# Optimization experiments

Hardware: AMD Instinct MI355X
Metric: run time of the kernel (lower is better)

Reference implementation:

```python
"""One inference step of a hybrid diffusion / flow-matching backbone (DEPTH layers), run for two request groups with shared weights.

Each layer: adaLN modulation from SiLU(cond) (cond = c for latent tokens, c_ctx for context tokens) ->
pre-RMSNorm -> ONE combined input projection whose columns are partitioned among four parallel mixers
(A: bidirectional chunkwise retention, B: bidirectional RG-LRU after a centred width-4 depthwise conv,
 C: windowed GQA with per-head sink logit + QK-norm + 2-D axial rotary on latents,
 D: bidirectional S5 complex-diagonal SSM + GLU) plus per-branch gate logits -> each branch projected to
D_MODEL -> per-channel sigmoid-gated sum -> one output projection -> gated residual;
then pre-RMSNorm + adaLN -> squared-ReLU MLP -> gated residual.
Context tokens read only context tokens; latent tokens read all context tokens (softmax: context keys in the
same softmax; scans: each direction starts from that direction's final context state).

Inputs:
  x_prompt (BATCH, SEQ, D_MODEL)        context tokens of new requests (group i)
  x_sample (DEC_BATCH, DEC_SEQ, D_MODEL) noisy latent tokens on a GRID_W-wide grid (group ii)
  cache_attn_k, cache_attn_v (DEC_BATCH, DEPTH, PAST_LEN, ATT_KV_HEADS, HEAD_DIM)
  state_ret   (DEC_BATCH, DEPTH, 2, RET_HEADS, RET_DK, RET_DV)   [2 = forward, backward]
  state_lru   (DEC_BATCH, DEPTH, 2, LRU_WIDTH)
  state_ssm_re, state_ssm_im (DEC_BATCH, DEPTH, 2, SSM_GROUPS, SSM_STATE)
  c (DEC_BATCH, D_MODEL), c_ctx (D_MODEL,), then per-layer weights stacked on a leading DEPTH axis.
Outputs (tuple):
  y_prompt (BATCH, SEQ, D_MODEL), y_sample (DEC_BATCH, DEC_SEQ, D_MODEL),
  new_attn_k, new_attn_v (BATCH, DEPTH, SEQ, ATT_KV_HEADS, HEAD_DIM),
  new_ret (BATCH, DEPTH, 2, RET_HEADS, RET_DK, RET_DV), new_lru (BATCH, DEPTH, 2, LRU_WIDTH),
  new_ssm_re, new_ssm_im (BATCH, DEPTH, 2, SSM_GROUPS, SSM_STATE)
"""
import math
import jax, jax.numpy as jnp
from jax import lax
import numpy as np

D_MODEL = 2048
BATCH = 32
SEQ = 256
DEPTH = 4
DEC_BATCH = 8
DEC_SEQ = 2048
PAST_LEN = 256

GRID_W = 64
BLOCK = 128
EPS = 1e-6
NEG_INF = -1e30
RET_HEADS = 4
RET_DK = 128
RET_DV = 128
RET_WIDTH = RET_HEADS * RET_DV
LRU_WIDTH = 512
LRU_BLOCKS = 4
LRU_BLOCK_DIM = LRU_WIDTH // LRU_BLOCKS
CONV_W = 4
CONV_LEFT = 2
LRU_C = 8.0
ATT_Q_HEADS = 4
ATT_KV_HEADS = 2
ATT_GROUP = ATT_Q_HEADS // ATT_KV_HEADS
HEAD_DIM = 128
WINDOW = 128
ROPE_BASE = 10000.0
SSM_WIDTH = 512
SSM_GROUP = 16
SSM_GROUPS = SSM_WIDTH // SSM_GROUP
SSM_STATE = 64
N_BRANCH = 4
BRANCH_WIDTH = 512
D_FF = 4 * D_MODEL
IN_SIZES = (RET_WIDTH, RET_WIDTH, RET_WIDTH, RET_WIDTH, LRU_WIDTH, LRU_WIDTH,
            ATT_Q_HEADS * HEAD_DIM, ATT_KV_HEADS * HEAD_DIM, ATT_KV_HEADS * HEAD_DIM,
            SSM_WIDTH, N_BRANCH * D_MODEL)
IN_TOTAL = 4 * RET_WIDTH + 2 * LRU_WIDTH + (ATT_Q_HEADS + 2 * ATT_KV_HEADS) * HEAD_DIM + SSM_WIDTH + N_BRANCH * D_MODEL


def rms_norm(x, g):
    xf = x.astype(jnp.float32)
    y = xf * lax.rsqrt(jnp.mean(xf * xf, axis=-1, keepdims=True) + EPS)
    return (y * g.astype(jnp.float32)).astype(x.dtype)


def linear_scan(a, b, h0):
    b = b.at[:, 0].add(a[:, 0] * h0)
    def comb(l, r):
        return (l[0] * r[0], r[0] * l[1] + r[1])
    _, h = lax.associative_scan(comb, (a, b), axis=1)
    return h


def retention_scan(q, k, v, log_gamma, s0):
    B_, L = q.shape[:2]
    n = L // BLOCK
    qc = q.reshape(B_, n, BLOCK, RET_HEADS, RET_DK)
    kc = k.reshape(B_, n, BLOCK, RET_HEADS, RET_DK)
    vc = v.reshape(B_, n, BLOCK, RET_HEADS, RET_DV)
    idx = jnp.arange(BLOCK, dtype=jnp.float32)
    rel = idx[:, None] - idx[None, :]
    decay = jnp.where(rel >= 0, jnp.exp(jnp.maximum(rel, 0.0)[None] * log_gamma[:, None, None]), 0.0)
    scores = jnp.einsum('bnihd,bnjhd->bnhij', qc, kc) * decay
    intra = jnp.einsum('bnhij,bnjhe->bnihe', scores, vc)
    w_end = jnp.exp((BLOCK - 1 - idx)[:, None] * log_gamma[None, :])
    kv = jnp.einsum('bnjhd,bnjhe->bnhde', kc * w_end[..., None], vc)
    chunk_decay = jnp.exp(BLOCK * log_gamma)[:, None, None]
    def step(s, kv_n):
        return chunk_decay * s + kv_n, s
    s_last, s_in = lax.scan(step, s0, jnp.moveaxis(kv, 1, 0))
    w_in = jnp.exp((idx + 1)[:, None] * log_gamma[None, :])
    cross = jnp.einsum('bnihd,bnhde->bnihe', qc * w_in[..., None], jnp.moveaxis(s_in, 0, 1))
    return (intra + cross).reshape(B_, L, RET_HEADS, RET_DV), s_last


def retention(q, k, v, g, decay_logit, gn_gain, s0):
    B_, L, _ = q.shape
    f32 = jnp.float32
    q = q.astype(f32).reshape(B_, L, RET_HEADS, RET_DK) * RET_DK ** -0.5
    k = k.astype(f32).reshape(B_, L, RET_HEADS, RET_DK)
    v = v.astype(f32).reshape(B_, L, RET_HEADS, RET_DV)
    log_gamma = -jax.nn.softplus(-decay_logit.astype(f32))
    o_f, s_f = retention_scan(q, k, v, log_gamma[0], s0[:, 0])
    o_b, s_b = retention_scan(jnp.flip(q, 1), jnp.flip(k, 1), jnp.flip(v, 1), log_gamma[1], s0[:, 1])
    o = o_f + jnp.flip(o_b, 1)
    mu = jnp.mean(o, axis=-1, keepdims=True)
    var = jnp.mean(jnp.square(o - mu), axis=-1, keepdims=True)
    o = ((o - mu) * lax.rsqrt(var + EPS)).reshape(B_, L, RET_WIDTH) * gn_gain.astype(f32)
    return jax.nn.silu(g.astype(f32)) * o, jnp.stack([s_f, s_b], axis=1)


def centred_conv(x, w, b):
    L = x.shape[1]
    xp = jnp.pad(x, ((0, 0), (CONV_LEFT, CONV_W - 1 - CONV_LEFT), (0, 0)))
    return sum(xp[:, j:j + L] * w[j] for j in range(CONV_W)) + b


def rglru_scan(x, w_a, b_a, w_x, b_x, lam, h0):
    B_, L, _ = x.shape
    xb = x.reshape(B_, L, LRU_BLOCKS, LRU_BLOCK_DIM)
    r = jax.nn.sigmoid(jnp.einsum('blnd,nde->blne', xb, w_a).reshape(B_, L, LRU_WIDTH) + b_a)
    i = jax.nn.sigmoid(jnp.einsum('blnd,nde->blne', xb, w_x).reshape(B_, L, LRU_WIDTH) + b_x)
    log_a = -LRU_C * r * jax.nn.softplus(-lam.astype(jnp.float32))
    a = jnp.exp(log_a)
    b = jnp.sqrt(-jnp.expm1(2.0 * log_a)) * (i * x)
    return linear_scan(a, b, h0)


def rglru_mixer(x, gate, p, s0):
    xc = centred_conv(x, p['lru_conv_w'], p['lru_conv_b']).astype(jnp.float32)
    outs, finals = [], []
    for d in range(2):
        xd = xc if d == 0 else jnp.flip(xc, 1)
        h = rglru_scan(xd, p['lru_wa'][d], p['lru_ba'][d], p['lru_wx'][d], p['lru_bx'][d], p['lru_lambda'][d], s0[:, d])
        finals.append(h[:, -1])
        outs.append(h if d == 0 else jnp.flip(h, 1))
    y = jax.nn.gelu(gate.astype(jnp.float32)) * (outs[0] + outs[1])
    return y, jnp.stack(finals, axis=1)


def axial_rope(x):
    L = x.shape[1]
    t = jnp.arange(L)
    row = (t // GRID_W).astype(jnp.float32)
    col = (t % GRID_W).astype(jnp.float32)
    n_pairs = HEAD_DIM // 4
    freqs = ROPE_BASE ** (-jnp.arange(n_pairs, dtype=jnp.float32) / n_pairs)
    ang = jnp.concatenate([row[:, None] * freqs, col[:, None] * freqs], axis=-1)
    cos = jnp.cos(ang)[None, :, None, :].astype(x.dtype)
    sin = jnp.sin(ang)[None, :, None, :].astype(x.dtype)
    x1, x2 = x[..., :HEAD_DIM // 2], x[..., HEAD_DIM // 2:]
    return jnp.concatenate([x1 * cos - x2 * sin, x2 * cos + x1 * sin], axis=-1)


def sink_attend(q, k, v, sink, mask):
    s = jnp.einsum('bqkgd,bskd->bkgqs', q, k).astype(jnp.float32) * HEAD_DIM ** -0.5
    if mask is not None:
        s = jnp.where(mask, s, NEG_INF)
    snk = sink.astype(jnp.float32)[None, :, :, None, None]
    m = jnp.maximum(jnp.max(s, axis=-1, keepdims=True), snk)
    pr = jnp.exp(s - m)
    denom = jnp.sum(pr, axis=-1, keepdims=True) + jnp.exp(snk - m)
    return jnp.einsum('bkgqs,bskd->bqkgd', (pr / denom).astype(v.dtype), v)


def context_attention(q, k, v, sink):
    B_, L = q.shape[:2]
    n = L // BLOCK
    qb = jnp.moveaxis(q.reshape(B_, n, BLOCK, ATT_KV_HEADS, ATT_GROUP, HEAD_DIM), 1, 0)
    snk = sink.reshape(ATT_KV_HEADS, ATT_GROUP)
    out = lax.map(lambda qi: sink_attend(qi, k, v, snk, None), qb)
    return jnp.moveaxis(out, 0, 1).reshape(B_, L, ATT_Q_HEADS * HEAD_DIM)


def latent_attention(q, k, v, ck, cv, sink):
    B_, L = q.shape[:2]
    n = L // BLOCK
    P = ck.shape[1]
    qg = q.reshape(B_, L, ATT_KV_HEADS, ATT_GROUP, HEAD_DIM)
    pad = ((0, 0), (BLOCK, BLOCK), (0, 0), (0, 0))
    kp, vp = jnp.pad(k, pad), jnp.pad(v, pad)
    snk = sink.reshape(ATT_KV_HEADS, ATT_GROUP)
    off = jnp.arange(BLOCK)[:, None] - jnp.arange(3 * BLOCK)[None, :] + BLOCK
    ctx_mask = jnp.ones((BLOCK, P), dtype=bool)
    def blk(i):
        start = i * BLOCK
        qi = lax.dynamic_slice_in_dim(qg, start, BLOCK, axis=1)
        ki = lax.dynamic_slice_in_dim(kp, start, 3 * BLOCK, axis=1)
        vi = lax.dynamic_slice_in_dim(vp, start, 3 * BLOCK, axis=1)
        kpos = start - BLOCK + jnp.arange(3 * BLOCK)
        band = (jnp.abs(off) <= WINDOW) & ((kpos >= 0) & (kpos < L))[None, :]
        mask = jnp.concatenate([band, ctx_mask], axis=1)
        return sink_attend(qi, jnp.concatenate([ki, ck], axis=1), jnp.concatenate([vi, cv], axis=1), snk, mask)
    out = lax.map(blk, jnp.arange(n))
    return jnp.moveaxis(out, 0, 1).reshape(B_, L, ATT_Q_HEADS * HEAD_DIM)


def s5_scan(u, a_re, a_im, log_dt, b_re, b_im, c_re, c_im, h0):
    f32 = jnp.float32
    B_, L, _ = u.shape
    lam = lax.complex(a_re.astype(f32), a_im.astype(f32))
    dt = jnp.exp(log_dt.astype(f32))[:, None]
    a_bar = jnp.exp(lam * dt)
    b_bar = ((a_bar - 1.0) / lam)[..., None] * lax.complex(b_re.astype(f32), b_im.astype(f32))
    ug = u.reshape(B_, L, SSM_GROUPS, SSM_GROUP).astype(jnp.complex64)
    bu = jnp.einsum('blgc,gpc->blgp', ug, b_bar)
    a_seq = jnp.broadcast_to(a_bar, (1, L, SSM_GROUPS, SSM_STATE))
    h = linear_scan(a_seq, bu, h0)
    y = jnp.einsum('blgp,gcp->blgc', h, lax.complex(c_re.astype(f32), c_im.astype(f32))).real
    return y.reshape(B_, L, SSM_WIDTH), h[:, -1]


def s5_mixer(u, p, s0):
    f32 = jnp.float32
    uf = u.astype(f32)
    outs, finals = [], []
    for d in range(2):
        ud = uf if d == 0 else jnp.flip(uf, 1)
        y, hl = s5_scan(ud, p['ssm_a_re'][d], p['ssm_a_im'][d], p['ssm_log_dt'][d], p['ssm_b_re'][d],
                        p['ssm_b_im'][d], p['ssm_c_re'][d], p['ssm_c_im'][d], s0[:, d])
        finals.append(hl)
        outs.append(y if d == 0 else jnp.flip(y, 1))
    y = jax.nn.gelu(outs[0] + outs[1] + p['ssm_d'].astype(f32) * uf)
    out = y * jax.nn.sigmoid(y @ p['ssm_w_glu'].astype(f32) + p['ssm_b_glu'].astype(f32))
    return out, jnp.stack(finals, axis=1)


def token_mixers(h, p, ctx_cache):
    f32 = jnp.float32
    B_, L, _ = h.shape
    is_ctx = ctx_cache is None
    offs = [int(o) for o in np.cumsum(IN_SIZES)[:-1]]
    rq, rk, rv, rg, lx, lgate, aq, ak, av, su, gates = jnp.split(h @ p['w_in'], offs, axis=-1)
    if is_ctx:
        s_ret0 = jnp.zeros((B_, 2, RET_HEADS, RET_DK, RET_DV), f32)
        s_lru0 = jnp.zeros((B_, 2, LRU_WIDTH), f32)
        s_ssm0 = jnp.zeros((B_, 2, SSM_GROUPS, SSM_STATE), jnp.complex64)
    else:
        ck, cv, s_ret0, s_lru0, s_re0, s_im0 = ctx_cache
        s_ret0 = s_ret0.astype(f32)
        s_lru0 = s_lru0.astype(f32)
        s_ssm0 = lax.complex(s_re0.astype(f32), s_im0.astype(f32))
    o_ret, s_ret = retention(rq, rk, rv, rg, p['ret_decay_logit'], p['ret_gn'], s_ret0)
    o_lru, s_lru = rglru_mixer(lx, lgate, p, s_lru0)
    q = rms_norm(aq.reshape(B_, L, ATT_Q_HEADS, HEAD_DIM), p['att_q_norm'])
    k = rms_norm(ak.reshape(B_, L, ATT_KV_HEADS, HEAD_DIM), p['att_k_norm'])
    v = av.reshape(B_, L, ATT_KV_HEADS, HEAD_DIM)
    if is_ctx:
        o_att = context_attention(q, k, v, p['att_sink'])
    else:
        o_att = latent_attention(axial_rope(q), axial_rope(k), v, ck.astype(k.dtype), cv.astype(v.dtype), p['att_sink'])
    o_ssm, s_ssm = s5_mixer(su, p, s_ssm0)
    g = gates.reshape(B_, L, N_BRANCH, D_MODEL)
    merged = 0.0
    for n_b, o_b in enumerate((o_ret, o_lru, o_att, o_ssm)):
        merged = merged + jax.nn.sigmoid(g[:, :, n_b]) * (o_b.astype(h.dtype) @ p['w_br'][n_b])
    out = merged @ p['w_out']
    if is_ctx:
        return out, (k, v, s_ret, s_lru, s_ssm.real, s_ssm.imag)
    return out, None


def trunk_layer(x, cond, p, ctx_cache):
    mod = jax.nn.silu(cond) @ p['w_mod'] + p['b_mod']
    sh1, sc1, g1, sh2, sc2, g2 = jnp.split(mod[:, None, :], 6, axis=-1)
    h = rms_norm(x, p['norm1']) * (1.0 + sc1) + sh1
    out, st = token_mixers(h, p, ctx_cache)
    x = x + g1 * out
    h = rms_norm(x, p['norm2']) * (1.0 + sc2) + sh2
    f = jnp.square(jax.nn.relu(h @ p['w_ff1'])) @ p['w_ff2']
    return x + g2 * f, st


def setup_inputs(seed: int = 0) -> dict:
    key = jax.random.key(seed)
    keys = iter(jax.random.split(key, 64))
    f32 = jnp.float32
    def nrm(shape, scale):
        return jax.random.normal(next(keys), shape, f32) * scale
    def unif(shape, lo, hi):
        return jax.random.uniform(next(keys), shape, f32, lo, hi)
    gam = 1.0 - 2.0 ** (-5.0 - jnp.arange(RET_HEADS, dtype=f32))
    a0 = unif((DEPTH, 2, LRU_WIDTH), 0.9, 0.999)
    return {
        'x_prompt': nrm((BATCH, SEQ, D_MODEL), 1.0),
        'x_sample': nrm((DEC_BATCH, DEC_SEQ, D_MODEL), 1.0),
        'cache_attn_k': nrm((DEC_BATCH, DEPTH, PAST_LEN, ATT_KV_HEADS, HEAD_DIM), 1.0),
        'cache_attn_v': nrm((DEC_BATCH, DEPTH, PAST_LEN, ATT_KV_HEADS, HEAD_DIM), 1.0),
        'state_ret': nrm((DEC_BATCH, DEPTH, 2, RET_HEADS, RET_DK, RET_DV), 1.0),
        'state_lru': nrm((DEC_BATCH, DEPTH, 2, LRU_WIDTH), 0.5),
        'state_ssm_re': nrm((DEC_BATCH, DEPTH, 2, SSM_GROUPS, SSM_STATE), 0.1),
        'state_ssm_im': nrm((DEC_BATCH, DEPTH, 2, SSM_GROUPS, SSM_STATE), 0.1),
        'c': nrm((DEC_BATCH, D_MODEL), 1.0),
        'c_ctx': nrm((D_MODEL,), 1.0),
        'w_mod': nrm((DEPTH, D_MODEL, 6 * D_MODEL), 0.5 * D_MODEL ** -0.5),
        'b_mod': nrm((DEPTH, 6 * D_MODEL), 0.02),
        'norm1': 1.0 + nrm((DEPTH, D_MODEL), 0.02),
        'w_in': nrm((DEPTH, D_MODEL, IN_TOTAL), D_MODEL ** -0.5),
        'ret_decay_logit': jnp.log(gam / (1.0 - gam)) + nrm((DEPTH, 2, RET_HEADS), 0.1),
        'ret_gn': 1.0 + nrm((DEPTH, RET_WIDTH), 0.02),
        'lru_conv_w': nrm((DEPTH, CONV_W, LRU_WIDTH), CONV_W ** -0.5),
        'lru_conv_b': nrm((DEPTH, LRU_WIDTH), 0.02),
        'lru_wa': nrm((DEPTH, 2, LRU_BLOCKS, LRU_BLOCK_DIM, LRU_BLOCK_DIM), LRU_BLOCK_DIM ** -0.5),
        'lru_ba': nrm((DEPTH, 2, LRU_WIDTH), 0.02),
        'lru_wx': nrm((DEPTH, 2, LRU_BLOCKS, LRU_BLOCK_DIM, LRU_BLOCK_DIM), LRU_BLOCK_DIM ** -0.5),
        'lru_bx': nrm((DEPTH, 2, LRU_WIDTH), 0.02),
        'lru_lambda': jnp.log(a0 / (1.0 - a0)),
        'att_q_norm': 1.0 + nrm((DEPTH, HEAD_DIM), 0.02),
        'att_k_norm': 1.0 + nrm((DEPTH, HEAD_DIM), 0.02),
        'att_sink': nrm((DEPTH, ATT_Q_HEADS), 0.5),
        'ssm_a_re': -0.5 + nrm((DEPTH, 2, SSM_GROUPS, SSM_STATE), 0.01),
        'ssm_a_im': math.pi * jnp.arange(SSM_STATE, dtype=f32) + nrm((DEPTH, 2, SSM_GROUPS, SSM_STATE), 0.01),
        'ssm_log_dt': unif((DEPTH, 2, SSM_GROUPS), math.log(1e-3), math.log(1e-1)),
        'ssm_b_re': nrm((DEPTH, 2, SSM_GROUPS, SSM_STATE, SSM_GROUP), (2 * SSM_GROUP) ** -0.5),
        'ssm_b_im': nrm((DEPTH, 2, SSM_GROUPS, SSM_STATE, SSM_GROUP), (2 * SSM_GROUP) ** -0.5),
        'ssm_c_re': nrm((DEPTH, 2, SSM_GROUPS, SSM_GROUP, SSM_STATE), SSM_STATE ** -0.5),
        'ssm_c_im': nrm((DEPTH, 2, SSM_GROUPS, SSM_GROUP, SSM_STATE), SSM_STATE ** -0.5),
        'ssm_d': nrm((DEPTH, SSM_WIDTH), 1.0),
        'ssm_w_glu': nrm((DEPTH, SSM_WIDTH, SSM_WIDTH), SSM_WIDTH ** -0.5),
        'ssm_b_glu': nrm((DEPTH, SSM_WIDTH), 0.02),
        'w_br': nrm((DEPTH, N_BRANCH, BRANCH_WIDTH, D_MODEL), BRANCH_WIDTH ** -0.5),
        'w_out': nrm((DEPTH, D_MODEL, D_MODEL), D_MODEL ** -0.5),
        'norm2': 1.0 + nrm((DEPTH, D_MODEL), 0.02),
        'w_ff1': nrm((DEPTH, D_MODEL, D_FF), D_MODEL ** -0.5),
        'w_ff2': nrm((DEPTH, D_FF, D_MODEL), D_FF ** -0.5),
    }


def reference(x_prompt, x_sample, cache_attn_k, cache_attn_v, state_ret, state_lru, state_ssm_re, state_ssm_im,
              c, c_ctx, w_mod, b_mod, norm1, w_in, ret_decay_logit, ret_gn, lru_conv_w, lru_conv_b,
              lru_wa, lru_ba, lru_wx, lru_bx, lru_lambda, att_q_norm, att_k_norm, att_sink,
              ssm_a_re, ssm_a_im, ssm_log_dt, ssm_b_re, ssm_b_im, ssm_c_re, ssm_c_im, ssm_d,
              ssm_w_glu, ssm_b_glu, w_br, w_out, norm2, w_ff1, w_ff2):
    y_prompt, y_sample = x_prompt, x_sample
    cond_ctx = c_ctx[None, :]
    ks, vs, rets, lrus, sres, sims = [], [], [], [], [], []
    for l in range(DEPTH):
        p = {
            'w_mod': w_mod[l], 'b_mod': b_mod[l], 'norm1': norm1[l], 'w_in': w_in[l],
            'ret_decay_logit': ret_decay_logit[l], 'ret_gn': ret_gn[l],
            'lru_conv_w': lru_conv_w[l], 'lru_conv_b': lru_conv_b[l], 'lru_wa': lru_wa[l], 'lru_ba': lru_ba[l],
            'lru_wx': lru_wx[l], 'lru_bx': lru_bx[l], 'lru_lambda': lru_lambda[l],
            'att_q_norm': att_q_norm[l], 'att_k_norm': att_k_norm[l], 'att_sink': att_sink[l],
            'ssm_a_re': ssm_a_re[l], 'ssm_a_im': ssm_a_im[l], 'ssm_log_dt': ssm_log_dt[l],
            'ssm_b_re': ssm_b_re[l], 'ssm_b_im': ssm_b_im[l], 'ssm_c_re': ssm_c_re[l], 'ssm_c_im': ssm_c_im[l],
            'ssm_d': ssm_d[l], 'ssm_w_glu': ssm_w_glu[l], 'ssm_b_glu': ssm_b_glu[l],
            'w_br': w_br[l], 'w_out': w_out[l], 'norm2': norm2[l], 'w_ff1': w_ff1[l], 'w_ff2': w_ff2[l],
        }
        y_prompt, st = trunk_layer(y_prompt, cond_ctx, p, None)
        ks.append(st[0]); vs.append(st[1]); rets.append(st[2]); lrus.append(st[3]); sres.append(st[4]); sims.append(st[5])
        cache_l = (cache_attn_k[:, l], cache_attn_v[:, l], state_ret[:, l], state_lru[:, l],
                   state_ssm_re[:, l], state_ssm_im[:, l])
        y_sample, _ = trunk_layer(y_sample, c, p, cache_l)
    new_attn_k = jnp.stack(ks, axis=1)
    new_attn_v = jnp.stack(vs, axis=1)
    new_ret = jnp.stack(rets, axis=1)
    new_lru = jnp.stack(lrus, axis=1)
    new_ssm_re = jnp.stack(sres, axis=1)
    new_ssm_im = jnp.stack(sims, axis=1)
    return (y_prompt, y_sample, new_attn_k, new_attn_v, new_ret, new_lru, new_ssm_re, new_ssm_im)
```

## Files before the change

kernel.hip:

```cpp
#include <hip/hip_runtime.h>
#include <cstdio>
#include <cstdint>

#define LAS __attribute__((address_space(3)))
typedef unsigned short bf16_t;
typedef short bf16x8 __attribute__((ext_vector_type(8)));
typedef short s16x4 __attribute__((ext_vector_type(4)));
typedef float f32x4 __attribute__((ext_vector_type(4)));
typedef float f32x2 __attribute__((ext_vector_type(2)));
typedef unsigned u32x4 __attribute__((ext_vector_type(4)));
typedef unsigned u32x2 __attribute__((ext_vector_type(2)));

namespace pg8 {
constexpr int BM = 256, BK = 64, HALF = 128, HTB = HALF * BK * 2, STAGE_BYTES = 8 * HTB, NXCD = 8, WGM = 8;
__host__ __device__ __forceinline__ int lds_byte(int r, int c) { const int st = (r >> 4) * 2 + (c >> 5), rr = r & 15, cc = c & 31, ob = rr * 64 + cc * 2; return st * 1024 + (ob ^ (((ob >> 9) & 1) << 5)); }
__host__ __device__ __forceinline__ void stage_rc(int b, int& R, int& C) { const int st = b / 1024, sb = b % 1024, swz = sb ^ (((sb >> 9) & 1) << 5); R = (st >> 1) * 16 + swz / 64; C = (st & 1) * 32 + (swz % 64) / 2; }
__host__ __device__ __forceinline__ int perm32(int rho) { const int n = rho >> 4, i = rho & 15; return 8 * (i >> 2) + 4 * n + (i & 3); }
struct Unit { int pm, pn; };
struct Gemm { const bf16_t* A; const bf16_t* Bt; int M, N, K, lda, ldb, a_shift, a_mask, a_gstride; };
struct StaticOrder {
    int nM, nN, nwg, G, c;
    __host__ __device__ void init(int M, int N, int G_, int c_) { nM = M / BM; nN = N / BM; nwg = nM * nN; G = G_; c = c_; }
    __host__ __device__ bool next(int i, Unit& u) const {
        const long L = (long)i * G + c; if (L >= nwg) return false;
        int wgid = (int)L; { const int q = nwg / NXCD, r = nwg % NXCD, xcd = wgid % NXCD, off = wgid / NXCD; wgid = (xcd < r ? xcd * (q + 1) : r * (q + 1) + (xcd - r) * q) + off; }
        const int nig = WGM * nN, gid = wgid / nig, fm = gid * WGM, gsz = (nM - fm) < WGM ? (nM - fm) : WGM;
        u.pm = fm + ((wgid % nig) % gsz); u.pn = (wgid % nig) / gsz; return true;
    }
};
__device__ __forceinline__ unsigned cvt_pk_bf16(float lo, float hi) { unsigned r; asm volatile("v_cvt_pk_bf16_f32 %0, %1, %2" : "=v"(r) : "v"(lo), "v"(hi)); return r; }

template <class Epi>
__device__ __forceinline__ void gemm_phase(LAS unsigned char* lds, const Gemm g, const StaticOrder& S, const Epi& E) {
    int tid = threadIdx.x; asm volatile("" : "+v"(tid)); const int wid = __builtin_amdgcn_readfirstlane(tid >> 6), lane = tid & 63, wr = wid >> 2, wc = wid & 3, fr = lane & 15, fq = lane >> 4;
    int K_ = g.K; asm volatile("" : "+s"(K_)); const int K = K_, nt = K / BK;
    unsigned voffA[2], voffB[2];
#pragma unroll
    for (int i = 0; i < 2; ++i) { int R, C; stage_rc(tid * 16 + i * 8192, R, C); const int Rb = Epi::PERM ? ((R & ~31) + perm32(R & 31)) : R;
        voffA[i] = (unsigned)(R * g.lda + C) * 2u; voffB[i] = (unsigned)(Rb * g.ldb + C) * 2u; }
    const size_t kstep = (size_t)(BK * 2);
    const size_t hsA = (size_t)HALF * g.lda * 2, hsB = (size_t)HALF * g.ldb * 2;
    const unsigned ldsw = (unsigned)wid * 1024u;
    const int aoff = lds_byte(wr * 64 + fr, fq * 8), boff = lds_byte(wc * 32 + fr, fq * 8);
#define PG8_SA(b, h) (((b) * 2 + (h)) * HTB)
#define PG8_SB(b, h) ((4 + (b) * 2 + (h)) * HTB)
#define PG8_STAGE(bufoff, gbase, voff) do { _Pragma("unroll") for (int _i = 0; _i < 2; ++_i) \
        __builtin_amdgcn_global_load_lds((const unsigned*)((const char*)(gbase) + (voff)[_i]), (LAS unsigned*)(lds + (bufoff) + ldsw + _i * 8192), 16, 0, 0); } while (0)
#define PG8_LDA(dst, b, h) do { _Pragma("unroll") for (int m = 0; m < 4; ++m) _Pragma("unroll") for (int k = 0; k < 2; ++k) dst[m][k] = *(const LAS bf16x8*)(lds + PG8_SA(b, h) + aoff + m * 2048 + k * 1024); } while (0)
#define PG8_LDB(dst, b, h) do { _Pragma("unroll") for (int n = 0; n < 2; ++n) _Pragma("unroll") for (int k = 0; k < 2; ++k) dst[n][k] = *(const LAS bf16x8*)(lds + PG8_SB(b, h) + boff + n * 2048 + k * 1024); } while (0)
#define PG8_MMA(ai, bj, At, Bt) do { __builtin_amdgcn_s_setprio(1); _Pragma("unroll") for (int m = 0; m < 4; ++m) _Pragma("unroll") for (int n = 0; n < 2; ++n) _Pragma("unroll") for (int k = 0; k < 2; ++k) \
        acc[ai][bj][m][n] = __builtin_amdgcn_mfma_f32_16x16x32_bf16(Bt[n][k], At[m][k], acc[ai][bj][m][n], 0, 0, 0); __builtin_amdgcn_s_setprio(0); } while (0)
#define PG8_WAIT_V(n) asm volatile("s_waitcnt vmcnt(" #n ")" ::: "memory")
#define PG8_WAIT_L(n) asm volatile("s_waitcnt lgkmcnt(" #n ")" ::: "memory")
#define PG8_BAR __builtin_amdgcn_s_barrier()
#define PG8_SCHED __builtin_amdgcn_sched_barrier(0)
#define PG8_UA(u) ((const char*)g.A + (size_t)(u).pm * 2 * hsA + (size_t)((((u).pn >> g.a_shift) & g.a_mask) * g.a_gstride) * 2)
#define PG8_UB(u) ((const char*)g.Bt + (size_t)(u).pn * 2 * hsB)
    Unit cur, nxt; int ui = 0;
    if (!S.next(0, cur)) return;
    f32x4 acc[2][2][4][2];
#pragma unroll
    for (int a = 0; a < 2; ++a)
#pragma unroll
        for (int b = 0; b < 2; ++b)
#pragma unroll
            for (int m = 0; m < 4; ++m)
#pragma unroll
                for (int n = 0; n < 2; ++n) acc[a][b][m][n] = (f32x4){0.f, 0.f, 0.f, 0.f};
    bf16x8 At[4][2], B0[2][2], B1[2][2];
    const char* cA = PG8_UA(cur); const char* cB = PG8_UB(cur);
    PG8_STAGE(PG8_SB(0, 0), cB, voffB); PG8_STAGE(PG8_SB(0, 1), cB + hsB, voffB); PG8_STAGE(PG8_SA(0, 0), cA, voffA); PG8_STAGE(PG8_SA(0, 1), cA + hsA, voffA);
    if (wr == 1) PG8_BAR;
    PG8_WAIT_V(2); PG8_BAR;
    PG8_STAGE(PG8_SB(1, 0), cB + kstep, voffB); PG8_STAGE(PG8_SA(1, 0), cA + kstep, voffA); PG8_STAGE(PG8_SB(1, 1), cB + hsB + kstep, voffB);
    PG8_WAIT_V(6); PG8_BAR;
    for (;;) {
        const bool has_next = S.next(ui + 1, nxt);
        const char* nA = has_next ? PG8_UA(nxt) : cA; const char* nB = has_next ? PG8_UB(nxt) : cB;
        for (int t = 0; t < nt; t += 2) {
            const bool last = (t == nt - 2);
            const char* a1 = cA + (size_t)(t + 1) * kstep;
            const char* a2 = last ? nA : cA + (size_t)(t + 2) * kstep; const char* b2 = last ? nB : cB + (size_t)(t + 2) * kstep;
            const char* a3 = a2 + kstep; const char* b3 = b2 + kstep;
            PG8_LDB(B0, 0, 0); PG8_LDB(B1, 0, 1); PG8_SCHED; PG8_LDA(At, 0, 0); PG8_STAGE(PG8_SA(1, 1), a1 + hsA, voffA);
            PG8_WAIT_V(8); PG8_WAIT_L(0); PG8_BAR; PG8_MMA(0, 0, At, B0); PG8_MMA(0, 1, At, B1); PG8_BAR; PG8_SCHED;
            PG8_LDA(At, 0, 1); PG8_STAGE(PG8_SB(0, 0), b2, voffB); PG8_STAGE(PG8_SB(0, 1), b2 + hsB, voffB); PG8_STAGE(PG8_SA(0, 0), a2, voffA);
            PG8_WAIT_V(8); PG8_WAIT_L(0); PG8_BAR; PG8_MMA(1, 0, At, B0); PG8_MMA(1, 1, At, B1); PG8_BAR; PG8_SCHED;
            PG8_LDB(B0, 1, 0); PG8_LDB(B1, 1, 1); PG8_SCHED; PG8_LDA(At, 1, 0); PG8_STAGE(PG8_SA(0, 1), a2 + hsA, voffA);
            PG8_WAIT_V(8); PG8_WAIT_L(0); PG8_BAR; PG8_MMA(0, 0, At, B0); PG8_MMA(0, 1, At, B1); PG8_BAR; PG8_SCHED;
            PG8_LDA(At, 1, 1); PG8_STAGE(PG8_SB(1, 0), b3, voffB); PG8_STAGE(PG8_SB(1, 1), b3 + hsB, voffB); PG8_STAGE(PG8_SA(1, 0), a3, voffA);
            PG8_WAIT_V(8); PG8_WAIT_L(0); PG8_BAR; PG8_MMA(1, 0, At, B0); PG8_MMA(1, 1, At, B1); PG8_BAR; PG8_SCHED;
        }
        if (wr == 0) PG8_BAR;
        E(acc, cur, wr, wc, fr, fq);
        if (!has_next) break;
#pragma unroll
        for (int a = 0; a < 2; ++a)
#pragma unroll
            for (int b = 0; b < 2; ++b)
#pragma unroll
                for (int m = 0; m < 4; ++m)
#pragma unroll
                    for (int n = 0; n < 2; ++n) acc[a][b][m][n] = (f32x4){0.f, 0.f, 0.f, 0.f};
        cur = nxt; cA = nA; cB = nB; ++ui;
        if (wr == 1) PG8_BAR;
    }
    PG8_WAIT_V(0);
    PG8_BAR;
#undef PG8_SA
#undef PG8_SB
#undef PG8_STAGE
#undef PG8_LDA
#undef PG8_LDB
#undef PG8_MMA
#undef PG8_WAIT_V
#undef PG8_WAIT_L
#undef PG8_BAR
#undef PG8_SCHED
#undef PG8_UA
#undef PG8_UB
}
}
#define XB_TMO      128
#define XB_XCNT(j)  (256  + 64 * (j))
#define XB_XSUB(j)  (1280 + 64 * (j))
#define XB_XGEN(j)  (2304 + 64 * (j))
#define XB_TOP      3328
#define XB_TOPGEN   3392
#define XCD_BAR_WORDS 3456
#define XB_SPIN_CAP (1u << 18)

__device__ __forceinline__ unsigned xb_ld(unsigned* p)              { return __hip_atomic_load(p, __ATOMIC_RELAXED, __HIP_MEMORY_SCOPE_AGENT); }
__device__ __forceinline__ unsigned xb_add(unsigned* p, unsigned v) { return __hip_atomic_fetch_add(p, v, __ATOMIC_RELAXED, __HIP_MEMORY_SCOPE_AGENT); }
__device__ __forceinline__ unsigned xb_xcc_id() { return (unsigned)__builtin_amdgcn_s_getreg((3 << 11) | 20) & 0xFu; }
#define XB_SPIN(cond, bar) do { unsigned _sp = 0; while (cond) { __builtin_amdgcn_s_sleep(1); \
    if ((++_sp & 255u) == 0u) { if (xb_ld(&(bar)[XB_TMO])) break; if (_sp > XB_SPIN_CAP) { atomicAdd(&(bar)[XB_TMO], 1u); break; } } } } while (0)

struct XcdBarrier {
    unsigned* bar; unsigned x;
    volatile LAS unsigned* st;
};

__device__ __forceinline__ XcdBarrier xcd_barrier_post(unsigned* bar, volatile LAS unsigned* st) {
    XcdBarrier b; b.bar = bar; b.x = xb_xcc_id(); b.st = st;
    if (threadIdx.x == 0) (void)xb_add(&bar[XB_XCNT(b.x)], 1u);
    return b;
}
__device__ __forceinline__ void xcd_barrier_complete(unsigned* bar, unsigned x, unsigned& nloc, unsigned& nx) {
    const unsigned G = gridDim.x * gridDim.y * gridDim.z;
    unsigned sum, cnt, mine, sp = 0u;
    for (;;) {
        sum = 0u; cnt = 0u; mine = 0u;
#pragma unroll
        for (unsigned j = 0; j < 16; ++j) { const unsigned c = xb_ld(&bar[XB_XCNT(j)]); sum += c; cnt += (c > 0u) ? 1u : 0u; mine = (j == x) ? c : mine; }
        if (sum == G) break;
        __builtin_amdgcn_s_sleep(1);
        if ((++sp & 255u) == 0u) { if (xb_ld(&bar[XB_TMO])) break; if (sp > XB_SPIN_CAP) { atomicAdd(&bar[XB_TMO], 1u); break; } }
    }
    nloc = mine > 0u ? mine : 1u; nx = cnt > 0u ? cnt : 1u;
}

__device__ __forceinline__ void xcd_barrier(const XcdBarrier& b) {
    asm volatile("s_waitcnt vmcnt(0)" ::: "memory");
    __syncthreads();
    if (threadIdx.x == 0) {
        unsigned* bar = b.bar;
        __builtin_amdgcn_s_waitcnt(0);
        unsigned nloc = b.st[0], nx = b.st[1];
        if (nloc == 0u) { xcd_barrier_complete(bar, b.x, nloc, nx); b.st[0] = nloc; b.st[1] = nx; }
        const unsigned old = xb_add(&bar[XB_XSUB(b.x)], 1u);
        const unsigned gen = old / nloc;
        if (old + 1u == (gen + 1u) * nloc) {
            __builtin_amdgcn_fence(__ATOMIC_RELEASE, "agent");
            asm volatile("s_waitcnt vmcnt(0)" ::: "memory");
            const unsigned og = xb_add(&bar[XB_TOP], 1u);
            const unsigned tg = og / nx;
            if (og + 1u == (tg + 1u) * nx) xb_add(&bar[XB_TOPGEN], 1u);
            else XB_SPIN(xb_ld(&bar[XB_TOPGEN]) == tg, bar);
            __builtin_amdgcn_fence(__ATOMIC_ACQUIRE, "agent");
            xb_add(&bar[XB_XGEN(b.x)], 1u);
            asm volatile("s_waitcnt vmcnt(0)" ::: "memory");
        } else {
            XB_SPIN(xb_ld(&bar[XB_XGEN(b.x)]) == gen, bar);
            __builtin_amdgcn_fence(__ATOMIC_ACQUIRE, "agent");
            asm volatile("s_waitcnt vmcnt(0)" ::: "memory");
        }
    }
    __syncthreads();
}

constexpr int D = 2048, MCTX = 8192, MLAT = 16384, MTOK = 24576, DEPTH = 4, DFF = 8192;
constexpr int NPROJ = 4608;
constexpr int C_RQ = 0, C_RK = 512, C_RV = 1024, C_RG = 1536, C_LX = 2048, C_LG = 2560, C_AQ = 3072, C_AK = 3584, C_AV = 3840, C_SU = 4096;
constexpr int NCHUNK16 = MTOK / 16;
constexpr int NCHUNK128 = MTOK / 128;
constexpr float EPS = 1e-6f, LOG2E = 1.4426950408889634f;
enum { I_XP = 0, I_XS, I_CK, I_CV, I_SRET, I_SLRU, I_SSRE, I_SSIM, I_C, I_CCTX, I_WMOD, I_BMOD, I_NORM1, I_WIN, I_RDEC, I_RGN, I_LCW, I_LCB, I_LWA, I_LBA, I_LWX, I_LBX, I_LLAM,
       I_QN, I_KN, I_SINK, I_SARE, I_SAIM, I_SLDT, I_SBRE, I_SBIM, I_SCRE, I_SCIM, I_SD, I_SWGLU, I_SBGLU, I_WBR, I_WOUT, I_NORM2, I_WFF1, I_WFF2, N_IN };
constexpr size_t O_YP = 0, O_YS = 16777216, O_NK = 50331648, O_NV = 58720256, O_NRET = 67108864, O_NLRU = 83886080, O_NSRE = 84017152, O_NSIM = 84541440, O_END = 85065728;
constexpr size_t MiB = 1u << 20;
constexpr size_t WS_CTL = 0, CTL_ZERO_BYTES = 1 * MiB;
constexpr size_t WS_MOD = 1 * MiB;
constexpr size_t WS_A16 = 3 * MiB;
constexpr size_t WS_SPV = WS_A16 + 512 * 1024;
constexpr size_t WS_SSMK = 4 * MiB;
constexpr size_t WS_SSMC = 20 * MiB;
constexpr size_t WS_SSMB = 36 * MiB;
constexpr size_t WS_WGLU = 52 * MiB;
constexpr size_t WS_WLRU = 54 * MiB;
constexpr size_t WS_WIN1 = 62 * MiB;
constexpr size_t WS_WGATE = 134 * MiB;
constexpr size_t WS_WBR = 262 * MiB;
constexpr size_t WS_WOUT = 294 * MiB;
constexpr size_t WS_WFF1 = 326 * MiB;
constexpr size_t WS_WFF2 = 454 * MiB;
constexpr size_t WS_H = 582 * MiB;
constexpr size_t WS_PROJ = 678 * MiB;
constexpr size_t WS_O = 894 * MiB;
constexpr size_t WS_P = 990 * MiB;
constexpr size_t WS_MG = 1374 * MiB;
constexpr size_t WS_XB = 1470 * MiB;
constexpr size_t WS_END = 1566 * MiB;
constexpr size_t WS_XC = WS_P;
constexpr size_t WS_LA = WS_XC + 24 * MiB;
constexpr size_t WS_LB = WS_LA + 48 * MiB;
constexpr size_t WS_HF = WS_LB + 48 * MiB;
constexpr size_t WS_YS = WS_HF + 48 * MiB;
constexpr size_t WS_BU = WS_YS + 24 * MiB;
constexpr size_t WS_HS = WS_BU + 48 * MiB;
constexpr size_t WS_KV = WS_HS + 24 * MiB;
constexpr size_t WS_SIN = WS_KV + 96 * MiB;
static_assert(WS_SIN + 48 * MiB <= WS_XB, "mixer temporaries fit");
constexpr int CW_BAR = 4096;
constexpr int LDS_BYTES = 147456, LDS_MISC = 143360;

typedef const float* fptr_t;
typedef __attribute__((address_space(4))) const fptr_t* tab_t;
__device__ __forceinline__ tab_t in_tab() { tab_t t = (tab_t)__builtin_amdgcn_kernarg_segment_ptr(); asm volatile("" : "+s"(t)); return t; }
#define INP(i) (in_tab()[i])
__device__ __forceinline__ float bf2f(unsigned short b) { return __uint_as_float(((unsigned)b) << 16); }
__device__ __forceinline__ float bflo(unsigned w) { return __uint_as_float(w << 16); }
__device__ __forceinline__ float bfhi(unsigned w) { return __uint_as_float(w & 0xffff0000u); }
__device__ __forceinline__ unsigned pk2(float lo, float hi) { return pg8::cvt_pk_bf16(lo, hi); }
__device__ __forceinline__ bf16x8 pack8(const f32x4 a, const f32x4 b) { u32x4 w; w.x = pk2(a[0], a[1]); w.y = pk2(a[2], a[3]); w.z = pk2(b[0], b[1]); w.w = pk2(b[2], b[3]); return __builtin_bit_cast(bf16x8, w); }
__device__ __forceinline__ float sigmoidf_(float x) { return __builtin_amdgcn_rcpf(1.0f + __builtin_amdgcn_exp2f(-x * LOG2E)); }
__device__ __forceinline__ float siluf_(float x) { return x * sigmoidf_(x); }
__device__ __forceinline__ float gelu_tanh(float x) {
    const float u = 0.7978845608028654f * (x + 0.044715f * x * x * x); return x * sigmoidf_(2.0f * u); }
__device__ __forceinline__ f32x4 mfma16(bf16x8 a, bf16x8 b, f32x4 c) { return __builtin_amdgcn_mfma_f32_16x16x32_bf16(a, b, c, 0, 0, 0); }
__device__ __forceinline__ bf16x8 frag_tr(const LAS unsigned char* img, int ldb, int klo, int khi, int n0, int lane) {
    const int q = (lane & 15) >> 2, p = lane & 3;
    const s16x4 lo = __builtin_amdgcn_ds_read_tr16_b64_v4i16((LAS s16x4*)(img + (klo + q) * ldb + (n0 + 4 * p) * 2));
    const s16x4 hi = __builtin_amdgcn_ds_read_tr16_b64_v4i16((LAS s16x4*)(img + (khi + q) * ldb + (n0 + 4 * p) * 2));
    return __builtin_shufflevector(lo, hi, 0, 1, 2, 3, 4, 5, 6, 7);
}
template <int R> __device__ __forceinline__ void stage_rows(LAS unsigned char* img, int ldl, const bf16_t* src, size_t ldg, int tid) {
#pragma unroll
    for (int c = tid; c < R * 16; c += 512) { const int row = c >> 4, ch = c & 15; *(LAS u32x4*)(img + row * ldl + ch * 16) = *(const u32x4*)(src + (size_t)row * ldg + ch * 8); }
}
__device__ __forceinline__ int mod_row(int pm) { return pm < 32 ? 0 : 1 + ((pm - 32) >> 3); }

struct EpiStore {
    static constexpr bool PERM = true;
    bf16_t* O; int ldc; int relu2; int dry;
    __device__ __forceinline__ void operator()(const f32x4 (&acc)[2][2][4][2], const pg8::Unit& u, int wr, int wc, int fr, int fq) const {
        const int row0 = u.pm * 256 + wr * 64 + fr, col0 = u.pn * 256 + wc * 32 + 8 * fq;
#pragma unroll
        for (int ai = 0; ai < 2; ++ai)
#pragma unroll
            for (int m = 0; m < 4; ++m) { bf16_t* rowp = O + (size_t)(row0 + ai * 128 + m * 16) * ldc + col0;
#pragma unroll
                for (int bj = 0; bj < 2; ++bj) { f32x4 v0 = acc[ai][bj][m][0], v1 = acc[ai][bj][m][1];
                    if (relu2) {
#pragma unroll
                        for (int j = 0; j < 4; ++j) { const float a = fmaxf(v0[j], 0.f), b = fmaxf(v1[j], 0.f); v0[j] = a * a; v1[j] = b * b; } }
                    u32x4 w; w.x = pk2(v0[0], v0[1]); w.y = pk2(v0[2], v0[3]); w.z = pk2(v1[0], v1[1]); w.w = pk2(v1[2], v1[3]);
                    if (dry) asm volatile("" :: "v"(w)); else *(u32x4*)(rowp + bj * 128) = w; } }
    }
};
struct EpiResid {
    static constexpr bool PERM = true;
    const bf16_t* Xi; bf16_t* Xo; float* Xf; const float* gmod; int dry;
    __device__ __forceinline__ void operator()(const f32x4 (&acc)[2][2][4][2], const pg8::Unit& u, int wr, int wc, int fr, int fq) const {
        const int row0 = u.pm * 256 + wr * 64 + fr, col0 = u.pn * 256 + wc * 32 + 8 * fq;
        const float* gp = gmod + (size_t)mod_row(u.pm) * 12288 + col0;
        f32x4 gv[2][2];
#pragma unroll
        for (int bj = 0; bj < 2; ++bj)
#pragma unroll
            for (int n = 0; n < 2; ++n) gv[bj][n] = *(const f32x4*)(gp + bj * 128 + n * 4);
#pragma unroll
        for (int ai = 0; ai < 2; ++ai)
#pragma unroll
            for (int m = 0; m < 4; ++m) { const size_t ro = (size_t)(row0 + ai * 128 + m * 16) * D + col0;
#pragma unroll
                for (int bj = 0; bj < 2; ++bj) { const size_t o = ro + bj * 128;
                    if (dry) { const f32x4 t_ = gv[bj][0] * acc[ai][bj][m][0] + gv[bj][1] * acc[ai][bj][m][1]; asm volatile("" :: "v"(t_)); continue; }
                    const u32x4 xw = *(const u32x4*)(Xi + o);
                    f32x4 v0 = (f32x4){bflo(xw.x), bfhi(xw.x), bflo(xw.y), bfhi(xw.y)} + gv[bj][0] * acc[ai][bj][m][0];
                    f32x4 v1 = (f32x4){bflo(xw.z), bfhi(xw.z), bflo(xw.w), bfhi(xw.w)} + gv[bj][1] * acc[ai][bj][m][1];
                    if (Xf) { *(f32x4*)(Xf + o) = v0; *(f32x4*)(Xf + o + 4) = v1; }
                    else { u32x4 w; w.x = pk2(v0[0], v0[1]); w.y = pk2(v0[2], v0[3]); w.z = pk2(v1[0], v1[1]); w.w = pk2(v1[2], v1[3]); *(u32x4*)(Xo + o) = w; } } }
    }
};
struct EpiGate {
    static constexpr bool PERM = false;
    const bf16_t* P; bf16_t* MG;
    __device__ __forceinline__ void operator()(const f32x4 (&acc)[2][2][4][2], const pg8::Unit& u, int wr, int wc, int fr, int fq) const {
        const int row0 = u.pm * 256 + wr * 64 + fr, ch0 = u.pn * 64 + wc * 16 + 4 * fq;
#pragma unroll
        for (int ai = 0; ai < 2; ++ai)
#pragma unroll
            for (int m = 0; m < 4; ++m) { const size_t row = (size_t)(row0 + ai * 128 + m * 16);
                f32x4 s = (f32x4){0.f, 0.f, 0.f, 0.f};
#pragma unroll
                for (int b = 0; b < 4; ++b) { const u32x2 pw = *(const u32x2*)(P + row * 8192 + b * 2048 + ch0); const f32x4 a = acc[ai][b >> 1][m][b & 1];
                    s[0] += sigmoidf_(a[0]) * bflo(pw.x); s[1] += sigmoidf_(a[1]) * bfhi(pw.x); s[2] += sigmoidf_(a[2]) * bflo(pw.y); s[3] += sigmoidf_(a[3]) * bfhi(pw.y); }
                u32x2 w; w.x = pk2(s[0], s[1]); w.y = pk2(s[2], s[3]); *(u32x2*)(MG + row * D + ch0) = w; }
    }
};
struct EpiLru {
    static constexpr bool PERM = true;
    const bf16_t* XC; bf16_t* LA; bf16_t* LB; const float* ba; const float* bx; const float* lam;
    __device__ __forceinline__ void operator()(const f32x4 (&acc)[2][2][4][2], const pg8::Unit& u, int wr, int wc, int fr, int fq) const {
        const int row0 = u.pm * 256 + wr * 64 + fr, d = u.pn >> 2;
#pragma unroll
        for (int n = 0; n < 2; ++n) { const int ch0 = (u.pn & 3) * 128 + wc * 32 + 8 * fq + 4 * n;
            const f32x4 bav = *(const f32x4*)(ba + d * 512 + ch0), bxv = *(const f32x4*)(bx + d * 512 + ch0), spv = *(const f32x4*)(lam + d * 512 + ch0);
#pragma unroll
            for (int ai = 0; ai < 2; ++ai)
#pragma unroll
                for (int m = 0; m < 4; ++m) { const size_t row = (size_t)(row0 + ai * 128 + m * 16);
                    const u32x2 xw = *(const u32x2*)(XC + row * 512 + ch0);
                    const f32x4 xv = (f32x4){bflo(xw.x), bfhi(xw.x), bflo(xw.y), bfhi(xw.y)};
                    f32x4 la, lb;
#pragma unroll
                    for (int e = 0; e < 4; ++e) { const float r = sigmoidf_(acc[ai][0][m][n][e] + bav[e]), ig = sigmoidf_(acc[ai][1][m][n][e] + bxv[e]);
                        const float l2 = r * spv[e], a = __builtin_amdgcn_exp2f(l2); la[e] = l2; lb[e] = sqrtf(fmaxf(1.0f - a * a, 0.f)) * ig * xv[e]; }
                    u32x2 w; w.x = pk2(la[0], la[1]); w.y = pk2(la[2], la[3]); *(u32x2*)(LA + row * 1024 + d * 512 + ch0) = w;
                    w.x = pk2(lb[0], lb[1]); w.y = pk2(lb[2], lb[3]); *(u32x2*)(LB + row * 1024 + d * 512 + ch0) = w; } }
    }
};
struct EpiGlu {
    static constexpr bool PERM = true;
    const bf16_t* YS; bf16_t* O; const float* bg;
    __device__ __forceinline__ void operator()(const f32x4 (&acc)[2][2][4][2], const pg8::Unit& u, int wr, int wc, int fr, int fq) const {
        const int row0 = u.pm * 256 + wr * 64 + fr, col0 = u.pn * 256 + wc * 32 + 8 * fq;
#pragma unroll
        for (int ai = 0; ai < 2; ++ai)
#pragma unroll
            for (int m = 0; m < 4; ++m) { const size_t row = (size_t)(row0 + ai * 128 + m * 16);
#pragma unroll
                for (int bj = 0; bj < 2; ++bj) { const int col = col0 + bj * 128;
                    const u32x4 yw = *(const u32x4*)(YS + row * 512 + col);
                    const float yv[8] = {bflo(yw.x), bfhi(yw.x), bflo(yw.y), bfhi(yw.y), bflo(yw.z), bfhi(yw.z), bflo(yw.w), bfhi(yw.w)};
                    float o[8];
#pragma unroll
                    for (int e = 0; e < 8; ++e) o[e] = yv[e] * sigmoidf_(acc[ai][bj][m][e >> 2][e & 3] + bg[col + e]);
                    u32x4 w; w.x = pk2(o[0], o[1]); w.y = pk2(o[2], o[3]); w.z = pk2(o[4], o[5]); w.w = pk2(o[6], o[7]);
                    *(u32x4*)(O + row * D + 1536 + col) = w; } }
    }
};

template <int MODE> __device__ __forceinline__ int src_col(int n_out, int coloff) {
    if (MODE == 0) return coloff + n_out;
    const int pn = n_out >> 8, c = n_out & 255, b = 2 * (c >> 7) + ((c >> 4) & 1), chl = 16 * ((c >> 5) & 3) + (c & 15);
    return coloff + b * 2048 + pn * 64 + chl;
}
template <int MODE> __device__ __forceinline__ void tr_item(const float* W, int ldsrc, int coloff, int K, bf16_t* WT, int row_off, int nblk, LAS float* scr, int item, int lane) {
    const int kb = item / nblk, nb = item % nblk, k0 = 64 * kb, n0 = 32 * nb;
    const int col = src_col<MODE>(n0 + (lane & 31), coloff);
#pragma unroll
    for (int i = 0; i < 32; ++i) { const int kk = 2 * i + (lane >> 5); scr[kk * 33 + (lane & 31)] = W[(size_t)(k0 + kk) * ldsrc + col]; }
    asm volatile("s_waitcnt lgkmcnt(0)" ::: "memory");
    const int c = lane & 7;
#pragma unroll
    for (int j = 0; j < 4; ++j) { const int n = (lane >> 3) + 8 * j; const LAS float* s = scr + (8 * c) * 33 + n;
        u32x4 o; o.x = pk2(s[0 * 33], s[1 * 33]); o.y = pk2(s[2 * 33], s[3 * 33]); o.z = pk2(s[4 * 33], s[5 * 33]); o.w = pk2(s[6 * 33], s[7 * 33]);
        *(u32x4*)(WT + (size_t)(row_off + n0 + n) * K + k0 + 8 * c) = o; }
    asm volatile("s_waitcnt lgkmcnt(0)" ::: "memory");
}
__device__ __forceinline__ void prologue_weights(tab_t in, unsigned char* ws, LAS unsigned char* lds, int gw, int NGW, int wave, int lane) {
    LAS float* scr = (LAS float*)(lds + wave * 16384);
    constexpr int I1 = 32 * 144, I2 = 32 * 256, I3 = 8 * 64, I4 = 32 * 64, I5 = 32 * 256, I6 = 128 * 64, I7 = 8 * 16;
    constexpr int PER = I1 + I2 + 4 * I3 + I4 + I5 + I6 + I7;
    for (int it = gw; it < DEPTH * PER; it += NGW) {
        const int l = it / PER; int r = it % PER;
        if (r < I1) { tr_item<0>(in[I_WIN] + (size_t)l * 2048 * 12800, 12800, 0, 2048, (bf16_t*)(ws + WS_WIN1) + (size_t)l * 4608 * 2048, 0, 144, scr, r, lane); continue; } r -= I1;
        if (r < I2) { tr_item<1>(in[I_WIN] + (size_t)l * 2048 * 12800, 12800, 4608, 2048, (bf16_t*)(ws + WS_WGATE) + (size_t)l * 8192 * 2048, 0, 256, scr, r, lane); continue; } r -= I2;
        if (r < 4 * I3) { const int b = r / I3; tr_item<0>(in[I_WBR] + (size_t)(l * 4 + b) * 512 * 2048, 2048, 0, 512, (bf16_t*)(ws + WS_WBR) + (size_t)l * 8192 * 512, b * 2048, 64, scr, r % I3, lane); continue; } r -= 4 * I3;
        if (r < I4) { tr_item<0>(in[I_WOUT] + (size_t)l * 2048 * 2048, 2048, 0, 2048, (bf16_t*)(ws + WS_WOUT) + (size_t)l * 2048 * 2048, 0, 64, scr, r, lane); continue; } r -= I4;
        if (r < I5) { tr_item<0>(in[I_WFF1] + (size_t)l * 2048 * 8192, 8192, 0, 2048, (bf16_t*)(ws + WS_WFF1) + (size_t)l * 8192 * 2048, 0, 256, scr, r, lane); continue; } r -= I5;
        if (r < I6) { tr_item<0>(in[I_WFF2] + (size_t)l * 8192 * 2048, 2048, 0, 8192, (bf16_t*)(ws + WS_WFF2) + (size_t)l * 2048 * 8192, 0, 64, scr, r, lane); continue; } r -= I6;
        tr_item<0>(in[I_SWGLU] + (size_t)l * 512 * 512, 512, 0, 512, (bf16_t*)(ws + WS_WGLU) + (size_t)l * 512 * 512, 0, 16, scr, r, lane);
    }
}
__device__ __forceinline__ void prologue_lru_w(tab_t in, unsigned char* ws, int gtid, int NT) {
    bf16_t* WL = (bf16_t*)(ws + WS_WLRU);
    for (int idx = gtid; idx < DEPTH * 2048 * 16; idx += NT) {
        const int kc = idx & 15, rr = (idx >> 4) & 2047, l = idx >> 15;
        const int pn = rr >> 8, d = pn >> 2, nb = pn & 3, c = rr & 255, gate = c >> 7, cc = c & 127;
        const float* src = (gate ? in[I_LWX] : in[I_LWA]) + ((size_t)((l * 2 + d) * 4 + nb) * 128 + kc * 8) * 128 + cc;
        u32x4 o; o.x = pk2(src[0], src[128]); o.y = pk2(src[256], src[384]); o.z = pk2(src[512], src[640]); o.w = pk2(src[768], src[896]);
        *(u32x4*)(WL + ((size_t)l * 2048 + rr) * 128 + kc * 8) = o;
    }
    for (int idx = gtid; idx < DEPTH * 1024; idx += NT) ((float*)(ws + WS_SPV))[idx] = -8.0f * LOG2E * log1pf(__expf(-in[I_LLAM][idx]));
}
__device__ __forceinline__ void prologue_mod(tab_t in, unsigned char* ws, LAS unsigned char* lds, int bid, int G, int tid, int wave, int lane) {
    LAS float* sc = (LAS float*)lds;
    LAS float* red = (LAS float*)(lds + 73728);
    for (int i = tid; i < 9 * 2048; i += 512) { const int r = i >> 11, k = i & 2047; const float v = r == 0 ? in[I_CCTX][k] : in[I_C][(r - 1) * 2048 + k]; sc[i] = siluf_(v); }
    __syncthreads();
    float* MOD = (float*)(ws + WS_MOD);
    for (int it = bid; it < DEPTH * 192; it += G) {
        const int l = it / 192, cb = it % 192, col = cb * 64 + lane, kbase = wave * 256;
        const float* w = in[I_WMOD] + ((size_t)l * 2048 + kbase) * 12288 + col;
        float acc[9];
#pragma unroll
        for (int r = 0; r < 9; ++r) acc[r] = 0.f;
#pragma unroll 4
        for (int k = 0; k < 256; k += 4) {
            const float w0 = w[(size_t)k * 12288], w1 = w[(size_t)(k + 1) * 12288], w2 = w[(size_t)(k + 2) * 12288], w3 = w[(size_t)(k + 3) * 12288];
#pragma unroll
            for (int r = 0; r < 9; ++r) { const f32x4 s4 = *(const LAS f32x4*)(sc + r * 2048 + kbase + k); acc[r] += s4[0] * w0 + s4[1] * w1 + s4[2] * w2 + s4[3] * w3; }
        }
#pragma unroll
        for (int r = 0; r < 9; ++r) red[(wave * 9 + r) * 64 + lane] = acc[r];
        __syncthreads();
        for (int i = tid; i < 576; i += 512) { const int r = i >> 6, cl = i & 63; float s = in[I_BMOD][l * 12288 + cb * 64 + cl];
#pragma unroll
            for (int w8 = 0; w8 < 8; ++w8) s += red[(w8 * 9 + r) * 64 + cl];
            MOD[(size_t)(l * 9 + r) * 12288 + cb * 64 + cl] = s; }
        __syncthreads();
    }
}
__device__ __forceinline__ void cpow(float are, float aim, float dt, float tau, float& re, float& im) {
    const float mag = __expf(are * dt * tau); float rev = aim * dt * tau * 0.15915494309189535f; rev -= rintf(rev);
    re = mag * __builtin_amdgcn_cosf(rev); im = mag * __builtin_amdgcn_sinf(rev);
}
__device__ __forceinline__ void prologue_ssm(tab_t in, unsigned char* ws, LAS unsigned char* lds, int bid, int G, int tid) {
    LAS float* pw = (LAS float*)lds;
    LAS float* bb = pw + 2 * 17 * 64 * 2;
    LAS float* cc = bb + 2 * 64 * 16 * 2;
    LAS float* kf = cc + 2 * 16 * 64 * 2;
    LAS float* cf = kf + 2 * 16 * 256;
    for (int un = bid; un < DEPTH * 32; un += G) {
        const int l = un >> 5, g = un & 31;
        __syncthreads();
        if (tid < 128) { const int d = tid >> 6, p = tid & 63; const int ix = ((l * 2 + d) * 32 + g) * 64 + p;
            const float are = in[I_SARE][ix], aim = in[I_SAIM][ix], dt = __expf(in[I_SLDT][(l * 2 + d) * 32 + g]);
            for (int tau = 0; tau <= 16; ++tau) { float re, im; cpow(are, aim, dt, (float)tau, re, im); pw[((d * 17 + tau) * 64 + p) * 2] = re; pw[((d * 17 + tau) * 64 + p) * 2 + 1] = im;
                if (tau == 16) { float* A16 = (float*)(ws + WS_A16); A16[ix * 2] = re; A16[ix * 2 + 1] = im; }
                if (tau == 1) { const float zr = re - 1.0f, zi = im, den = 1.0f / (are * are + aim * aim); cf[(d * 64 + p) * 2] = (zr * are + zi * aim) * den; cf[(d * 64 + p) * 2 + 1] = (zi * are - zr * aim) * den; } }
        }
        __syncthreads();
        for (int i = tid; i < 2048; i += 512) { const int d = i >> 10, p = (i >> 4) & 63, c = i & 15;
            const size_t bix = ((size_t)((l * 2 + d) * 32 + g) * 64 + p) * 16 + c; const float br = in[I_SBRE][bix], bi = in[I_SBIM][bix], fr = cf[(d * 64 + p) * 2], fi = cf[(d * 64 + p) * 2 + 1];
            bb[i * 2] = fr * br - fi * bi; bb[i * 2 + 1] = fr * bi + fi * br;
            const int c2 = (i >> 6) & 15, p2 = i & 63; const size_t cix = ((size_t)((l * 2 + d) * 32 + g) * 16 + c2) * 64 + p2;
            cc[i * 2] = in[I_SCRE][cix]; cc[i * 2 + 1] = in[I_SCIM][cix]; }
        __syncthreads();
        for (int i = tid; i < 8192; i += 512) { const int d = i >> 12, tau = (i >> 8) & 15, c = (i >> 4) & 15, c2 = i & 15; float s = 0.f;
            for (int p = 0; p < 64; ++p) { const float cr = cc[((d * 16 + c) * 64 + p) * 2], ci = cc[((d * 16 + c) * 64 + p) * 2 + 1], ar = pw[((d * 17 + tau) * 64 + p) * 2], ai = pw[((d * 17 + tau) * 64 + p) * 2 + 1];
                const float wr = cr * ar - ci * ai, wi = cr * ai + ci * ar; s += wr * bb[((d * 64 + p) * 16 + c2) * 2] - wi * bb[((d * 64 + p) * 16 + c2) * 2 + 1]; }
            kf[i] = s; }
        __syncthreads();
        bf16_t* KM = (bf16_t*)(ws + WS_SSMK) + (size_t)(l * 32 + g) * 65536;
        bf16_t* CM = (bf16_t*)(ws + WS_SSMC) + (size_t)(l * 32 + g) * 65536;
        bf16_t* BMp = (bf16_t*)(ws + WS_SSMB) + (size_t)(l * 32 + g) * 65536;
        for (int i = tid; i < 32768; i += 512) {
            const int row = i >> 7, col = (i & 127) * 2;
            float v[2], w[2], z[2];
#pragma unroll
            for (int e = 0; e < 2; ++e) { const int cl = col + e;
                { const int t = row >> 4, c = row & 15, s = cl >> 4, c2 = cl & 15; float x = 0.f;
                  if (s <= t) x += kf[(0 * 16 + (t - s)) * 256 + c * 16 + c2];
                  if (s >= t) x += kf[(1 * 16 + (s - t)) * 256 + c * 16 + c2];
                  if (s == t && c == c2) x += in[I_SD][l * 512 + g * 16 + c];
                  v[e] = x; }
                { const int t = row >> 4, c = row & 15, d = cl >> 7, im = (cl >> 6) & 1, p = cl & 63, tau = d == 0 ? t + 1 : 16 - t;
                  const float cr = cc[((d * 16 + c) * 64 + p) * 2], ci = cc[((d * 16 + c) * 64 + p) * 2 + 1], ar = pw[((d * 17 + tau) * 64 + p) * 2], ai = pw[((d * 17 + tau) * 64 + p) * 2 + 1];
                  w[e] = im ? -(cr * ai + ci * ar) : (cr * ar - ci * ai); }
                { const int d = row >> 7, im = (row >> 6) & 1, p = row & 63, s = cl >> 4, c2 = cl & 15, tau = d == 0 ? 15 - s : s;
                  const float ar = pw[((d * 17 + tau) * 64 + p) * 2], ai = pw[((d * 17 + tau) * 64 + p) * 2 + 1], br = bb[((d * 64 + p) * 16 + c2) * 2], bi = bb[((d * 64 + p) * 16 + c2) * 2 + 1];
                  z[e] = im ? (ar * bi + ai * br) : (ar * br - ai * bi); } }
            *(unsigned*)(KM + (size_t)row * 256 + col) = pk2(v[0], v[1]);
            *(unsigned*)(CM + (size_t)row * 256 + col) = pk2(w[0], w[1]);
            *(unsigned*)(BMp + (size_t)row * 256 + col) = pk2(z[0], z[1]);
        }
    }
    __syncthreads();
}
__device__ __forceinline__ void norm_phase(const float* xp, const float* xs, bf16_t* XB, bool first, const float* gain, const float* modl, int sh_idx, int sc_idx, bf16_t* H, int gw, int NGW, int lane) {
    for (int row = gw; row < MTOK; row += NGW) {
        f32x4 v[8]; float ss = 0.f;
        if (first) { const float* src = row < MCTX ? xp + (size_t)row * D : xs + (size_t)(row - MCTX) * D;
#pragma unroll
            for (int j = 0; j < 4; ++j) { v[2 * j] = *(const f32x4*)(src + 8 * (lane + 64 * j)); v[2 * j + 1] = *(const f32x4*)(src + 8 * (lane + 64 * j) + 4); }
#pragma unroll
            for (int j = 0; j < 4; ++j) { u32x4 w; w.x = pk2(v[2 * j][0], v[2 * j][1]); w.y = pk2(v[2 * j][2], v[2 * j][3]); w.z = pk2(v[2 * j + 1][0], v[2 * j + 1][1]); w.w = pk2(v[2 * j + 1][2], v[2 * j + 1][3]);
                *(u32x4*)(XB + (size_t)row * D + 8 * (lane + 64 * j)) = w;
                v[2 * j] = (f32x4){bflo(w.x), bfhi(w.x), bflo(w.y), bfhi(w.y)}; v[2 * j + 1] = (f32x4){bflo(w.z), bfhi(w.z), bflo(w.w), bfhi(w.w)}; } }
        else {
#pragma unroll
            for (int j = 0; j < 4; ++j) { const u32x4 w = *(const u32x4*)(XB + (size_t)row * D + 8 * (lane + 64 * j));
                v[2 * j] = (f32x4){bflo(w.x), bfhi(w.x), bflo(w.y), bfhi(w.y)}; v[2 * j + 1] = (f32x4){bflo(w.z), bfhi(w.z), bflo(w.w), bfhi(w.w)}; } }
#pragma unroll
        for (int j = 0; j < 8; ++j) ss += (v[j][0] * v[j][0] + v[j][1] * v[j][1]) + (v[j][2] * v[j][2] + v[j][3] * v[j][3]);
#pragma unroll
        for (int o = 1; o < 64; o <<= 1) ss += __shfl_xor(ss, o);
        const float rstd = rsqrtf(ss * (1.0f / D) + EPS);
        const int r = row < MCTX ? 0 : 1 + ((row - MCTX) >> 11);
        const float* mp = modl + (size_t)r * 12288;
#pragma unroll
        for (int j = 0; j < 4; ++j) { const int col = 8 * (lane + 64 * j); u32x4 w;
#pragma unroll
            for (int h2 = 0; h2 < 2; ++h2) { const int c4 = col + 4 * h2;
                const f32x4 g4 = *(const f32x4*)(gain + c4), sc4 = *(const f32x4*)(mp + sc_idx * 2048 + c4), sh4 = *(const f32x4*)(mp + sh_idx * 2048 + c4);
                const f32x4 y = v[2 * j + h2] * rstd * g4 * (sc4 + 1.0f) + sh4;
                if (h2 == 0) { w.x = pk2(y[0], y[1]); w.y = pk2(y[2], y[3]); } else { w.z = pk2(y[0], y[1]); w.w = pk2(y[2], y[3]); } }
            *(u32x4*)(H + (size_t)row * D + col) = w; }
    }
}

__device__ __forceinline__ void m1_attn_prep(bf16_t* PROJ, const float* qn, const float* kn, float* out, int l, int gtid, int NT) {
    for (int idx = gtid; idx < MTOK * 128; idx += NT) {
        const int part = idx & 15, hs = (idx >> 4) & 7, row = idx >> 7; const bool ctx = row < MCTX;
        if (hs >= 6 && !ctx) continue;
        const int col = (hs < 4 ? C_AQ + hs * 128 : hs < 6 ? C_AK + (hs - 4) * 128 : C_AV + (hs - 6) * 128) + part * 8;
        bf16_t* p = PROJ + (size_t)row * NPROJ + col;
        const u32x4 w = *(const u32x4*)p;
        float x[8] = {bflo(w.x), bfhi(w.x), bflo(w.y), bfhi(w.y), bflo(w.z), bfhi(w.z), bflo(w.w), bfhi(w.w)};
        if (hs >= 6) { float* o = out + O_NV + ((size_t)((row >> 8) * 4 + l) * 256 + (row & 255)) * 256 + (hs - 6) * 128 + part * 8;
            *(f32x4*)o = (f32x4){x[0], x[1], x[2], x[3]}; *(f32x4*)(o + 4) = (f32x4){x[4], x[5], x[6], x[7]}; continue; }
        float ss = 0.f;
#pragma unroll
        for (int e = 0; e < 8; ++e) ss += x[e] * x[e];
        ss += __shfl_xor(ss, 1); ss += __shfl_xor(ss, 2); ss += __shfl_xor(ss, 4); ss += __shfl_xor(ss, 8);
        const float rstd = rsqrtf(ss * (1.0f / 128.0f) + EPS);
        const float* gn = (hs < 4 ? qn : kn) + part * 8;
#pragma unroll
        for (int e = 0; e < 8; ++e) x[e] = x[e] * rstd * gn[e];
        if (ctx) { if (hs >= 4) { float* o = out + O_NK + ((size_t)((row >> 8) * 4 + l) * 256 + (row & 255)) * 256 + (hs - 4) * 128 + part * 8;
                *(f32x4*)o = (f32x4){x[0], x[1], x[2], x[3]}; *(f32x4*)(o + 4) = (f32x4){x[4], x[5], x[6], x[7]}; } }
        else { const int t = (row - MCTX) & 2047; const float rp = (float)(t >> 6), cp = (float)(t & 63);
#pragma unroll
            for (int e = 0; e < 8; ++e) { const float other = __shfl_xor(x[e], 8); const int i = (part & 7) * 8 + e; const float pos = i < 32 ? rp : cp;
                float rev = pos * __builtin_amdgcn_exp2f(-(float)(i & 31) * 0.41524101186092029f) * 0.15915494309189535f; rev -= rintf(rev);
                const float cs = __builtin_amdgcn_cosf(rev), sn = __builtin_amdgcn_sinf(rev);
                x[e] = part < 8 ? x[e] * cs - other * sn : x[e] * cs + other * sn; } }
        u32x4 o; o.x = pk2(x[0], x[1]); o.y = pk2(x[2], x[3]); o.z = pk2(x[4], x[5]); o.w = pk2(x[6], x[7]);
        *(u32x4*)p = o;
    }
}
__device__ __forceinline__ void m1_lru_conv(const bf16_t* PROJ, bf16_t* XC, const float* cw, const float* cb, int gtid, int NT) {
    for (int idx = gtid; idx < MTOK * 64; idx += NT) {
        const int row = idx >> 6, c8 = (idx & 63) * 8;
        const int t = row < MCTX ? (row & 255) : ((row - MCTX) & 2047), L = row < MCTX ? 256 : 2048;
        float a[8];
#pragma unroll
        for (int e = 0; e < 8; ++e) a[e] = cb[c8 + e];
#pragma unroll
        for (int j = 0; j < 4; ++j) { const int tt = t - 2 + j;
            if (tt >= 0 && tt < L) { const u32x4 w = *(const u32x4*)(PROJ + (size_t)(row - 2 + j) * NPROJ + C_LX + c8);
                const float x[8] = {bflo(w.x), bfhi(w.x), bflo(w.y), bfhi(w.y), bflo(w.z), bfhi(w.z), bflo(w.w), bfhi(w.w)};
#pragma unroll
                for (int e = 0; e < 8; ++e) a[e] += cw[j * 512 + c8 + e] * x[e]; } }
        u32x4 o; o.x = pk2(a[0], a[1]); o.y = pk2(a[2], a[3]); o.z = pk2(a[4], a[5]); o.w = pk2(a[6], a[7]);
        *(u32x4*)(XC + (size_t)row * 512 + c8) = o;
    }
}
__device__ __forceinline__ void m1_ssm_bu(const bf16_t* PROJ, const bf16_t* BMl, float* BU, int unit, int wave, int lane) {
    const int g = unit >> 3, bt0 = (unit & 7) * 12, fr = lane & 15, G4 = lane >> 4;
    const bf16_t* BMg = BMl + (size_t)g * 65536;
    bf16x8 af[2][8];
#pragma unroll
    for (int qi = 0; qi < 2; ++qi)
#pragma unroll
        for (int ks = 0; ks < 8; ++ks) af[qi][ks] = *(const bf16x8*)(BMg + (size_t)((2 * wave + qi) * 16 + fr) * 256 + ks * 32 + G4 * 8);
    for (int bt = bt0; bt < bt0 + 12; ++bt) {
        const int chunk = bt * 16 + fr;
        const bf16_t* up = PROJ + (size_t)(chunk * 16 + (G4 >> 1)) * NPROJ + C_SU + 16 * g + 8 * (G4 & 1);
        f32x4 acc[2] = {(f32x4){0.f, 0.f, 0.f, 0.f}, (f32x4){0.f, 0.f, 0.f, 0.f}};
#pragma unroll
        for (int ks = 0; ks < 8; ++ks) { const bf16x8 b = *(const bf16x8*)(up + (size_t)(2 * ks) * NPROJ);
            acc[0] = mfma16(af[0][ks], b, acc[0]); acc[1] = mfma16(af[1][ks], b, acc[1]); }
#pragma unroll
        for (int qi = 0; qi < 2; ++qi) *(f32x4*)(BU + ((size_t)g * NCHUNK16 + chunk) * 256 + (2 * wave + qi) * 16 + 4 * G4) = acc[qi];
    }
}
__device__ __forceinline__ float ret_log2gamma(float logit) { return -log1pf(__expf(-logit)) * LOG2E; }
__device__ __forceinline__ void m1_ret_kv(const bf16_t* PROJ, float* KV, const float* decl, LAS unsigned char* lds, int unit, int tid, int wave, int lane) {
    const int cn = unit >> 2, hh = unit & 3, fr = lane & 15, G4 = lane >> 4;
    LAS unsigned char* Ks = lds; LAS unsigned char* Vf = lds + 128 * 288; LAS unsigned char* Vb = lds + 2 * 128 * 288;
    const float lgf = ret_log2gamma(decl[hh]), lgb = ret_log2gamma(decl[4 + hh]);
    const size_t row0 = (size_t)cn * 128;
    __syncthreads();
    stage_rows<128>(Ks, 288, PROJ + row0 * NPROJ + C_RK + hh * 128, NPROJ, tid);
#pragma unroll
    for (int c = tid; c < 128 * 16; c += 512) { const int j = c >> 4, ch = c & 15; const u32x4 w = *(const u32x4*)(PROJ + (row0 + j) * NPROJ + C_RV + hh * 128 + ch * 8);
        const float wf = __builtin_amdgcn_exp2f((float)(127 - j) * lgf), wb = __builtin_amdgcn_exp2f((float)j * lgb);
        const float x[8] = {bflo(w.x), bfhi(w.x), bflo(w.y), bfhi(w.y), bflo(w.z), bfhi(w.z), bflo(w.w), bfhi(w.w)};
        u32x4 o; o.x = pk2(x[0] * wf, x[1] * wf); o.y = pk2(x[2] * wf, x[3] * wf); o.z = pk2(x[4] * wf, x[5] * wf); o.w = pk2(x[6] * wf, x[7] * wf);
        *(LAS u32x4*)(Vf + j * 288 + ch * 16) = o;
        o.x = pk2(x[0] * wb, x[1] * wb); o.y = pk2(x[2] * wb, x[3] * wb); o.z = pk2(x[4] * wb, x[5] * wb); o.w = pk2(x[6] * wb, x[7] * wb);
        *(LAS u32x4*)(Vb + j * 288 + ch * 16) = o; }
    __syncthreads();
    f32x4 af[8], ab[8];
#pragma unroll
    for (int nt = 0; nt < 8; ++nt) { af[nt] = (f32x4){0.f, 0.f, 0.f, 0.f}; ab[nt] = (f32x4){0.f, 0.f, 0.f, 0.f}; }
#pragma unroll
    for (int ks = 0; ks < 4; ++ks) {
        const bf16x8 a = frag_tr(Ks, 288, 32 * ks + 8 * G4, 32 * ks + 8 * G4 + 4, 16 * wave, lane);
#pragma unroll
        for (int nt = 0; nt < 8; ++nt) { const bf16x8 bf = frag_tr(Vf, 288, 32 * ks + 8 * G4, 32 * ks + 8 * G4 + 4, 16 * nt, lane), bb = frag_tr(Vb, 288, 32 * ks + 8 * G4, 32 * ks + 8 * G4 + 4, 16 * nt, lane);
            af[nt] = mfma16(a, bf, af[nt]); ab[nt] = mfma16(a, bb, ab[nt]); }
    }
    float* base = KV + (size_t)((cn * 4 + hh) * 2) * 16384;
#pragma unroll
    for (int nt = 0; nt < 8; ++nt) { *(f32x4*)(base + (size_t)(16 * nt + fr) * 128 + 16 * wave + 4 * G4) = af[nt]; *(f32x4*)(base + 16384 + (size_t)(16 * nt + fr) * 128 + 16 * wave + 4 * G4) = ab[nt]; }
}

__device__ __forceinline__ void m2_attn_unit(const bf16_t* PROJ, const float* ck, const float* cv, bf16_t* O, const float* sink, LAS unsigned char* lds, int u, int l, int tid, int wave, int lane) {
    const int fr = lane & 15, G4 = lane >> 4;
    const bool lat = u >= 256; int seq, kvh, qb; size_t rbase;
    if (!lat) { seq = u >> 3; kvh = (u >> 2) & 1; qb = u & 3; rbase = (size_t)seq * 256; }
    else { const int v = u - 256; seq = v >> 6; kvh = (v >> 5) & 1; qb = v & 31; rbase = (size_t)MCTX + (size_t)seq * 2048; }
    const int head = 2 * kvh + (wave >> 2), qq = (wave & 3) * 16 + fr;
    LAS unsigned char* Ks = lds; LAS unsigned char* Vs = lds + 64 * 272;
    bf16x8 qf[4];
    { const bf16_t* qp = PROJ + (rbase + qb * 64 + qq) * NPROJ + C_AQ + head * 128 + G4 * 8;
#pragma unroll
      for (int ks = 0; ks < 4; ++ks) qf[ks] = *(const bf16x8*)(qp + ks * 32); }
    float mrun = sink[head] * LOG2E, lsum = G4 == 0 ? 1.0f : 0.0f;
    f32x4 oacc[8];
#pragma unroll
    for (int mt = 0; mt < 8; ++mt) oacc[mt] = (f32x4){0.f, 0.f, 0.f, 0.f};
    const float SC2 = 0.08838834764831845f * LOG2E;
    const int ntile = lat ? 9 : 4;
    for (int it = 0; it < ntile; ++it) {
        int kind = 0, mask = 0; size_t krow0 = 0; int p0 = 0;
        if (!lat) krow0 = rbase + 64 * it;
        else if (it < 5) { const int tb = qb - 2 + it; if (tb < 0 || tb >= 32) continue; krow0 = rbase + 64 * tb; mask = it == 0 ? 1 : it == 4 ? 2 : 0; }
        else { kind = 1; p0 = 64 * (it - 5); }
        __syncthreads();
        if (kind == 0) { stage_rows<64>(Ks, 272, PROJ + krow0 * NPROJ + C_AK + kvh * 128, NPROJ, tid); stage_rows<64>(Vs, 288, PROJ + krow0 * NPROJ + C_AV + kvh * 128, NPROJ, tid); }
        else {
#pragma unroll
            for (int c = tid; c < 64 * 16; c += 512) { const int j = c >> 4, ch = c & 15; const size_t off = ((size_t)((seq * 4 + l) * 256 + p0 + j)) * 256 + kvh * 128 + ch * 8;
                const f32x4 k0 = *(const f32x4*)(ck + off), k1 = *(const f32x4*)(ck + off + 4), v0 = *(const f32x4*)(cv + off), v1 = *(const f32x4*)(cv + off + 4);
                u32x4 o; o.x = pk2(k0[0], k0[1]); o.y = pk2(k0[2], k0[3]); o.z = pk2(k1[0], k1[1]); o.w = pk2(k1[2], k1[3]); *(LAS u32x4*)(Ks + j * 272 + ch * 16) = o;
                o.x = pk2(v0[0], v0[1]); o.y = pk2(v0[2], v0[3]); o.z = pk2(v1[0], v1[1]); o.w = pk2(v1[2], v1[3]); *(LAS u32x4*)(Vs + j * 288 + ch * 16) = o; } }
        __syncthreads();
        f32x4 sa[4];
#pragma unroll
        for (int nt = 0; nt < 4; ++nt) { sa[nt] = (f32x4){0.f, 0.f, 0.f, 0.f};
#pragma unroll
            for (int ks = 0; ks < 4; ++ks) sa[nt] = mfma16(*(const LAS bf16x8*)(Ks + (nt * 16 + fr) * 272 + (ks * 32 + G4 * 8) * 2), qf[ks], sa[nt]); }
        float tmax = -3.0e38f;
#pragma unroll
        for (int nt = 0; nt < 4; ++nt)
#pragma unroll
            for (int r = 0; r < 4; ++r) { const int jj = 16 * nt + 4 * G4 + r; float s = sa[nt][r] * SC2;
                if (mask == 1 && jj < qq) s = -3.0e38f; if (mask == 2 && jj > qq) s = -3.0e38f; sa[nt][r] = s; tmax = fmaxf(tmax, s); }
        tmax = fmaxf(tmax, __shfl_xor(tmax, 16)); tmax = fmaxf(tmax, __shfl_xor(tmax, 32));
        const float mnew = fmaxf(mrun, tmax), alpha = __builtin_amdgcn_exp2f(mrun - mnew); mrun = mnew;
        float ps = 0.f;
#pragma unroll
        for (int nt = 0; nt < 4; ++nt)
#pragma unroll
            for (int r = 0; r < 4; ++r) { const float p = __builtin_amdgcn_exp2f(sa[nt][r] - mnew); sa[nt][r] = p; ps += p; }
        lsum = lsum * alpha + ps;
        const bf16x8 pf0 = pack8(sa[0], sa[1]), pf1 = pack8(sa[2], sa[3]);
#pragma unroll
        for (int mt = 0; mt < 8; ++mt) { oacc[mt] = oacc[mt] * alpha;
            oacc[mt] = mfma16(frag_tr(Vs, 288, 4 * G4, 16 + 4 * G4, 16 * mt, lane), pf0, oacc[mt]);
            oacc[mt] = mfma16(frag_tr(Vs, 288, 32 + 4 * G4, 48 + 4 * G4, 16 * mt, lane), pf1, oacc[mt]); }
    }
    lsum += __shfl_xor(lsum, 16); lsum += __shfl_xor(lsum, 32);
    const float inv = 1.0f / lsum;
    bf16_t* op = O + (rbase + qb * 64 + qq) * D + 1024 + head * 128 + 4 * G4;
#pragma unroll
    for (int mt = 0; mt < 8; ++mt) { u32x2 w; w.x = pk2(oacc[mt][0] * inv, oacc[mt][1] * inv); w.y = pk2(oacc[mt][2] * inv, oacc[mt][3] * inv); *(u32x2*)(op + 16 * mt) = w; }
}
__device__ __forceinline__ void m2_ssm_scan(const float* BU, bf16_t* HS, const float* A16l, const float* sre, const float* sim, float* out, int l, int item, int tid) {
    const int seq = item >> 3, g = (item & 7) * 4 + (tid >> 7), c = tid & 127, dir = c >> 6, p = c & 63;
    const bool lat = seq >= 32; const int chunk0 = lat ? 512 + (seq - 32) * 128 : seq * 16, N = lat ? 128 : 16;
    const float ar = A16l[((dir * 32 + g) * 64 + p) * 2], ai = A16l[((dir * 32 + g) * 64 + p) * 2 + 1];
    float hr = 0.f, hi = 0.f;
    if (lat) { const size_t ix = ((size_t)(((seq - 32) * 4 + l) * 2 + dir) * 32 + g) * 64 + p; hr = sre[ix]; hi = sim[ix]; }
    const long step = dir == 0 ? 1 : -1; const int cfirst = chunk0 + (dir == 0 ? 0 : N - 1);
    const float* bp = BU + ((size_t)g * NCHUNK16 + cfirst) * 256 + dir * 128 + p;
    bf16_t* hp = HS + ((size_t)cfirst * 32 + g) * 256 + dir * 128 + p;
    for (int s0 = 0; s0 < N; s0 += 16) {
        float br[16], bi[16];
#pragma unroll
        for (int k = 0; k < 16; ++k) { br[k] = bp[(long)(s0 + k) * step * 256]; bi[k] = bp[(long)(s0 + k) * step * 256 + 64]; }
#pragma unroll
        for (int k = 0; k < 16; ++k) { bf16_t* h2 = hp + (long)(s0 + k) * step * 8192; h2[0] = (bf16_t)(pk2(hr, 0.f) & 0xffffu); h2[64] = (bf16_t)(pk2(hi, 0.f) & 0xffffu);
            const float nr = ar * hr - ai * hi + br[k], ni = ar * hi + ai * hr + bi[k]; hr = nr; hi = ni; }
    }
    if (!lat) { const size_t ix = ((size_t)((seq * 4 + l) * 2 + dir) * 32 + g) * 64 + p; out[O_NSRE + ix] = hr; out[O_NSIM + ix] = hi; }
}
template <int N> __device__ __forceinline__ f32x4 ret_scan_run(const float* KV, bf16_t* SIN, f32x4 S, float g128, int c0, int dir, size_t inner) {
    f32x4 kv[N];
#pragma unroll
    for (int st = 0; st < N; ++st) { const int cn = c0 + (dir == 0 ? st : N - 1 - st); kv[st] = *(const f32x4*)(KV + (size_t)cn * 131072 + inner); }
#pragma unroll
    for (int st = 0; st < N; ++st) { const int cn = c0 + (dir == 0 ? st : N - 1 - st); u32x2 w; w.x = pk2(S[0], S[1]); w.y = pk2(S[2], S[3]); *(u32x2*)(SIN + (size_t)cn * 131072 + inner) = w; S = S * g128 + kv[st]; }
    return S;
}
__device__ __forceinline__ void m2_ret_scan(const float* KV, bf16_t* SIN, const float* sret, const float* decl, float* out, int l, int gtid, int NT) {
    for (int idx = gtid; idx < 40 * 4 * 2 * 128 * 32; idx += NT) {
        const int dk4 = (idx & 31) * 4, dv = (idx >> 5) & 127, dir = (idx >> 12) & 1, hh = (idx >> 13) & 3, seq = idx >> 15;
        const bool lat = seq >= 32; const int c0 = lat ? 64 + (seq - 32) * 16 : seq * 2;
        const float g128 = __builtin_amdgcn_exp2f(128.0f * ret_log2gamma(decl[dir * 4 + hh]));
        const size_t inner = (size_t)(hh * 2 + dir) * 16384 + (size_t)dv * 128 + dk4;
        f32x4 S = (f32x4){0.f, 0.f, 0.f, 0.f};
        if (lat) { const float* sp = sret + ((size_t)((((seq - 32) * 4 + l) * 2 + dir) * 4 + hh) * 128 + dk4) * 128 + dv; S = (f32x4){sp[0], sp[128], sp[256], sp[384]};
            S = ret_scan_run<16>(KV, SIN, S, g128, c0, dir, inner); }
        else { S = ret_scan_run<2>(KV, SIN, S, g128, c0, dir, inner);
            float* op = out + O_NRET + ((size_t)(((seq * 4 + l) * 2 + dir) * 4 + hh) * 128 + dk4) * 128 + dv; op[0] = S[0]; op[128] = S[1]; op[256] = S[2]; op[384] = S[3]; }
    }
}

template <int T> __device__ __forceinline__ void lru_task(const bf16_t* LA, const bf16_t* LB, const bf16_t* PROJ, bf16_t* O, const float* slru, float* out, LAS unsigned char* lds, int l, bool lat, int seq, int cg, size_t rbase, int tid, int wave, int lane) {
    constexpr int TB = T < 16 ? T : 16;
    const int chl = lane & 15, seg = wave * 4 + (lane >> 4), ch = cg * 16 + chl;
    LAS float* sA = (LAS float*)lds;
    LAS float* sH = sA + 1024;
    LAS float* hl = (LAS float*)(lds + 8192) + tid;
    const bf16_t* pa = LA + (rbase + (size_t)seg * T) * 1024 + ch; const bf16_t* pb = LB + (rbase + (size_t)seg * T) * 1024 + ch;
    float As = 0.f, hf = 0.f, Ab = 0.f, hb = 0.f;
#pragma unroll 1
    for (int t0 = 0; t0 < T; t0 += TB) { unsigned short ra[TB], rb[TB]; const bf16_t* qa = pa + (size_t)t0 * 1024; const bf16_t* qb = pb + (size_t)t0 * 1024;
#pragma unroll
        for (int k = 0; k < TB; ++k) { ra[k] = qa[k * 1024]; rb[k] = qb[k * 1024]; }
#pragma unroll
        for (int k = 0; k < TB; ++k) { const float la = bf2f(ra[k]); hf = __builtin_amdgcn_exp2f(la) * hf + bf2f(rb[k]); As += la; } }
#pragma unroll 1
    for (int t0 = T - TB; t0 >= 0; t0 -= TB) { unsigned short ra[TB], rb[TB]; const bf16_t* qa = pa + (size_t)t0 * 1024 + 512; const bf16_t* qb = pb + (size_t)t0 * 1024 + 512;
#pragma unroll
        for (int k = 0; k < TB; ++k) { ra[k] = qa[k * 1024]; rb[k] = qb[k * 1024]; }
#pragma unroll
        for (int k = TB - 1; k >= 0; --k) { const float la = bf2f(ra[k]); hb = __builtin_amdgcn_exp2f(la) * hb + bf2f(rb[k]); Ab += la; } }
    __syncthreads();
    sA[seg * 16 + chl] = As; sH[seg * 16 + chl] = hf; sA[512 + seg * 16 + chl] = Ab; sH[512 + seg * 16 + chl] = hb;
    __syncthreads();
    float hinf = 0.f, hinb = 0.f;
    if (lat) { hinf = slru[(size_t)(((seq - 32) * 4 + l) * 2 + 0) * 512 + ch]; hinb = slru[(size_t)(((seq - 32) * 4 + l) * 2 + 1) * 512 + ch]; }
    for (int s = 0; s < seg; ++s) hinf = __builtin_amdgcn_exp2f(sA[s * 16 + chl]) * hinf + sH[s * 16 + chl];
    for (int s = 31; s > seg; --s) hinb = __builtin_amdgcn_exp2f(sA[512 + s * 16 + chl]) * hinb + sH[512 + s * 16 + chl];
    float h = hinf;
#pragma unroll 1
    for (int t0 = 0; t0 < T; t0 += TB) { unsigned short ra[TB], rb[TB]; const bf16_t* qa = pa + (size_t)t0 * 1024; const bf16_t* qb = pb + (size_t)t0 * 1024;
#pragma unroll
        for (int k = 0; k < TB; ++k) { ra[k] = qa[k * 1024]; rb[k] = qb[k * 1024]; }
#pragma unroll
        for (int k = 0; k < TB; ++k) { h = __builtin_amdgcn_exp2f(bf2f(ra[k])) * h + bf2f(rb[k]); hl[(t0 + k) * 512] = h; } }
    if (!lat && seg == 31) out[O_NLRU + (size_t)((seq * 4 + l) * 2 + 0) * 512 + ch] = h;
    h = hinb;
    const bf16_t* pg = PROJ + (rbase + (size_t)seg * T) * NPROJ + C_LG + ch; bf16_t* po = O + (rbase + (size_t)seg * T) * D + 512 + ch;
#pragma unroll 1
    for (int t0 = T - TB; t0 >= 0; t0 -= TB) { unsigned short ra[TB], rb[TB], rg[TB]; const bf16_t* qa = pa + (size_t)t0 * 1024 + 512; const bf16_t* qb = pb + (size_t)t0 * 1024 + 512; const bf16_t* qg = pg + (size_t)t0 * NPROJ; bf16_t* qo = po + (size_t)t0 * D;
#pragma unroll
        for (int k = 0; k < TB; ++k) { ra[k] = qa[k * 1024]; rb[k] = qb[k * 1024]; rg[k] = qg[k * NPROJ]; }
#pragma unroll
        for (int k = TB - 1; k >= 0; --k) { h = __builtin_amdgcn_exp2f(bf2f(ra[k])) * h + bf2f(rb[k]);
            const float y = gelu_tanh(bf2f(rg[k])) * (hl[(t0 + k) * 512] + h); qo[k * D] = (bf16_t)(pk2(y, 0.f) & 0xffffu); } }
    if (!lat && seg == 0) out[O_NLRU + (size_t)((seq * 4 + l) * 2 + 1) * 512 + ch] = h;
}
__device__ __forceinline__ void m3_lru_scan(const bf16_t* LA, const bf16_t* LB, const bf16_t* PROJ, bf16_t* O, const float* slru, float* out, LAS unsigned char* lds, int l, int task, int tid, int wave, int lane) {
    if (task < 256) { const int seq = 32 + (task >> 5); lru_task<64>(LA, LB, PROJ, O, slru, out, lds, l, true, seq, task & 31, (size_t)MCTX + (size_t)(seq - 32) * 2048, tid, wave, lane); }
    else { const int t2 = task - 256, seq = t2 >> 5; lru_task<8>(LA, LB, PROJ, O, slru, out, lds, l, false, seq, t2 & 31, (size_t)seq * 256, tid, wave, lane); }
}
__device__ __forceinline__ void m3_ssm_y(const bf16_t* PROJ, const bf16_t* KMl, const bf16_t* CMl, const bf16_t* HS, bf16_t* YS, int unit, int wave, int lane) {
    const int g = unit >> 3, bt0 = (unit & 7) * 12, fr = lane & 15, G4 = lane >> 4;
    const bf16_t* KMg = KMl + (size_t)g * 65536; const bf16_t* CMg = CMl + (size_t)g * 65536;
    bf16x8 kf[2][8], cf[2][8];
#pragma unroll
    for (int qi = 0; qi < 2; ++qi)
#pragma unroll
        for (int ks = 0; ks < 8; ++ks) { kf[qi][ks] = *(const bf16x8*)(KMg + (size_t)((2 * wave + qi) * 16 + fr) * 256 + ks * 32 + G4 * 8); cf[qi][ks] = *(const bf16x8*)(CMg + (size_t)((2 * wave + qi) * 16 + fr) * 256 + ks * 32 + G4 * 8); }
    for (int bt = bt0; bt < bt0 + 12; ++bt) {
        const int chunk = bt * 16 + fr;
        const bf16_t* up = PROJ + (size_t)(chunk * 16 + (G4 >> 1)) * NPROJ + C_SU + 16 * g + 8 * (G4 & 1);
        const bf16_t* hp = HS + ((size_t)chunk * 32 + g) * 256 + G4 * 8;
        f32x4 acc[2] = {(f32x4){0.f, 0.f, 0.f, 0.f}, (f32x4){0.f, 0.f, 0.f, 0.f}};
#pragma unroll
        for (int ks = 0; ks < 8; ++ks) { const bf16x8 bu = *(const bf16x8*)(up + (size_t)(2 * ks) * NPROJ), bh = *(const bf16x8*)(hp + ks * 32);
            acc[0] = mfma16(kf[0][ks], bu, acc[0]); acc[1] = mfma16(kf[1][ks], bu, acc[1]); acc[0] = mfma16(cf[0][ks], bh, acc[0]); acc[1] = mfma16(cf[1][ks], bh, acc[1]); }
#pragma unroll
        for (int qi = 0; qi < 2; ++qi) { const int t = 2 * wave + qi; u32x2 w; w.x = pk2(gelu_tanh(acc[qi][0]), gelu_tanh(acc[qi][1])); w.y = pk2(gelu_tanh(acc[qi][2]), gelu_tanh(acc[qi][3]));
            *(u32x2*)(YS + (size_t)(chunk * 16 + t) * 512 + g * 16 + 4 * G4) = w; }
    }
}
__device__ __forceinline__ void m3_ret_out(const bf16_t* PROJ, const bf16_t* SIN, bf16_t* O, const float* decl, const float* gnl, LAS unsigned char* lds, int unit, int tid, int wave, int lane) {
    const int cn = unit >> 2, hh = unit & 3, fr = lane & 15, G4 = lane >> 4;
    LAS unsigned char* Ks = lds; LAS unsigned char* Vs = lds + 128 * 272;
    const size_t row0 = (size_t)cn * 128;
    const float lgf = ret_log2gamma(decl[hh]), lgb = ret_log2gamma(decl[4 + hh]), scale = 0.08838834764831845f;
    __syncthreads();
    stage_rows<128>(Ks, 272, PROJ + row0 * NPROJ + C_RK + hh * 128, NPROJ, tid);
    stage_rows<128>(Vs, 288, PROJ + row0 * NPROJ + C_RV + hh * 128, NPROJ, tid);
    const int i = wave * 16 + fr;
    bf16x8 qf[4];
    { const bf16_t* qp = PROJ + (row0 + i) * NPROJ + C_RQ + hh * 128 + G4 * 8;
#pragma unroll
      for (int ks = 0; ks < 4; ++ks) qf[ks] = *(const bf16x8*)(qp + ks * 32); }
    __syncthreads();
    bf16x8 pf[4];
    {   f32x4 sa[8];
#pragma unroll
        for (int jt = 0; jt < 8; ++jt) { sa[jt] = (f32x4){0.f, 0.f, 0.f, 0.f};
#pragma unroll
            for (int ks = 0; ks < 4; ++ks) sa[jt] = mfma16(*(const LAS bf16x8*)(Ks + (jt * 16 + fr) * 272 + (ks * 32 + G4 * 8) * 2), qf[ks], sa[jt]); }
#pragma unroll
        for (int jt = 0; jt < 8; ++jt)
#pragma unroll
            for (int r = 0; r < 4; ++r) { const int dlt = i - (16 * jt + 4 * G4 + r); float f = 0.f;
                if (dlt >= 0) f += __builtin_amdgcn_exp2f((float)dlt * lgf); if (dlt <= 0) f += __builtin_amdgcn_exp2f((float)(-dlt) * lgb); sa[jt][r] *= f * scale; }
#pragma unroll
        for (int s = 0; s < 4; ++s) pf[s] = pack8(sa[2 * s], sa[2 * s + 1]);
    }
    const float wfi = __builtin_amdgcn_exp2f((float)(i + 1) * lgf) * scale, wbi = __builtin_amdgcn_exp2f((float)(128 - i) * lgb) * scale;
    const bf16_t* Sf = SIN + (size_t)((cn * 4 + hh) * 2) * 16384 + (size_t)fr * 128 + G4 * 8; const bf16_t* Sb = Sf + 16384;
    f32x4 o[8]; float sum = 0.f;
#pragma unroll
    for (int mt = 0; mt < 8; ++mt) {
        f32x4 oi = (f32x4){0.f, 0.f, 0.f, 0.f}, of = oi, ob = oi;
#pragma unroll
        for (int s = 0; s < 4; ++s) { oi = mfma16(frag_tr(Vs, 288, 32 * s + 4 * G4, 32 * s + 16 + 4 * G4, 16 * mt, lane), pf[s], oi);
            of = mfma16(*(const bf16x8*)(Sf + (size_t)mt * 2048 + s * 32), qf[s], of); ob = mfma16(*(const bf16x8*)(Sb + (size_t)mt * 2048 + s * 32), qf[s], ob); }
        o[mt] = oi + of * wfi + ob * wbi; sum += (o[mt][0] + o[mt][1]) + (o[mt][2] + o[mt][3]);
    }
    sum += __shfl_xor(sum, 16); sum += __shfl_xor(sum, 32);
    const float mu = sum * (1.0f / 128.0f); float q = 0.f;
#pragma unroll
    for (int mt = 0; mt < 8; ++mt) { o[mt] = o[mt] - mu; q += (o[mt][0] * o[mt][0] + o[mt][1] * o[mt][1]) + (o[mt][2] * o[mt][2] + o[mt][3] * o[mt][3]); }
    q += __shfl_xor(q, 16); q += __shfl_xor(q, 32);
    const float rstd = rsqrtf(q * (1.0f / 128.0f) + EPS);
#pragma unroll
    for (int mt = 0; mt < 8; ++mt) { const int dv0 = 16 * mt + 4 * G4; const f32x4 gn4 = *(const f32x4*)(gnl + hh * 128 + dv0);
        const u32x2 gw = *(const u32x2*)(PROJ + (row0 + i) * NPROJ + C_RG + hh * 128 + dv0);
        const float g0 = siluf_(bflo(gw.x)), g1 = siluf_(bfhi(gw.x)), g2 = siluf_(bflo(gw.y)), g3 = siluf_(bfhi(gw.y));
        u32x2 w; w.x = pk2(o[mt][0] * rstd * gn4[0] * g0, o[mt][1] * rstd * gn4[1] * g1); w.y = pk2(o[mt][2] * rstd * gn4[2] * g2, o[mt][3] * rstd * gn4[3] * g3);
        *(u32x2*)(O + (row0 + i) * D + hh * 128 + dv0) = w; }
}
#ifndef REP_M1A
#define REP_M1A 1
#endif
#ifndef REP_M1B
#define REP_M1B 1
#endif
#ifndef REP_M1C
#define REP_M1C 1
#endif
#ifndef REP_M2A
#define REP_M2A 1
#endif
#ifndef REP_M2B
#define REP_M2B 1
#endif
#ifndef REP_M2C
#define REP_M2C 1
#endif
#ifndef REP_M2D
#define REP_M2D 1
#endif
#ifndef REP_M3A
#define REP_M3A 1
#endif
#ifndef REP_M3B
#define REP_M3B 1
#endif
#ifndef REP_M3C
#define REP_M3C 1
#endif
#ifndef DRY_PROBE
#define DRY_PROBE 0
#endif
#ifndef REP_PRO
#define REP_PRO 1
#endif
#ifndef REP_NORM1
#define REP_NORM1 1
#endif
#ifndef REP_GIN
#define REP_GIN 1
#endif
#ifndef REP_M1
#define REP_M1 1
#endif
#ifndef REP_M2
#define REP_M2 1
#endif
#ifndef REP_M3
#define REP_M3 1
#endif
#ifndef REP_M4
#define REP_M4 1
#endif
#ifndef REP_GP
#define REP_GP 1
#endif
#ifndef REP_GG
#define REP_GG 1
#endif
#ifndef REP_GO
#define REP_GO 1
#endif
#ifndef REP_NORM2
#define REP_NORM2 1
#endif
#ifndef REP_FF1
#define REP_FF1 1
#endif
#ifndef REP_FF2
#define REP_FF2 1
#endif
#ifndef PH_PRO
#define PH_PRO 1
#endif
#ifndef PH_NORM1
#define PH_NORM1 1
#endif
#ifndef PH_GIN
#define PH_GIN 1
#endif
#ifndef PH_M1
#define PH_M1 1
#endif
#ifndef PH_M2
#define PH_M2 1
#endif
#ifndef PH_M3
#define PH_M3 1
#endif
#ifndef PH_M4
#define PH_M4 1
#endif
#ifndef PH_GP
#define PH_GP 1
#endif
#ifndef PH_GG
#define PH_GG 1
#endif
#ifndef PH_GO
#define PH_GO 1
#endif
#ifndef PH_NORM2
#define PH_NORM2 1
#endif
#ifndef PH_FFN
#define PH_FFN 1
#endif

struct Args { const float* in[N_IN]; float* out; unsigned char* ws; };
__global__ void __launch_bounds__(512, 2) fwd_kernel(Args a) {
    extern __shared__ __attribute__((aligned(16))) unsigned char lds_raw[];
    LAS unsigned char* lds = (LAS unsigned char*)lds_raw;
    int tid = threadIdx.x; const int bid = blockIdx.x, G = gridDim.x, NT = G * 512, NGW = G * 8;
    int lane, wave, gtid, gw;
#define REIDX() do { tid = threadIdx.x; asm volatile("" : "+v"(tid)); lane = tid & 63; wave = __builtin_amdgcn_readfirstlane(tid >> 6); gtid = bid * 512 + tid; gw = bid * 8 + wave; } while (0)
    REIDX();
    unsigned char* ws = (unsigned char*)in_tab()[N_IN + 1]; float* out = (float*)in_tab()[N_IN];
    if (tid < 4) ((LAS unsigned*)(lds + LDS_MISC))[tid] = 0u;
    __syncthreads();
    XcdBarrier bar = xcd_barrier_post((unsigned*)(ws + WS_CTL) + CW_BAR, (volatile LAS unsigned*)(lds + LDS_MISC));
#define GRID_BAR() do { XcdBarrier b2_ = bar; asm volatile("" : "+s"(b2_.x)); xcd_barrier(b2_); } while (0)
    float* MOD = (float*)(ws + WS_MOD);
    bf16_t* H = (bf16_t*)(ws + WS_H); bf16_t* PROJ = (bf16_t*)(ws + WS_PROJ); bf16_t* OB = (bf16_t*)(ws + WS_O); bf16_t* PB = (bf16_t*)(ws + WS_P); bf16_t* MG = (bf16_t*)(ws + WS_MG);
    bf16_t* XC = (bf16_t*)(ws + WS_XC); bf16_t* LA = (bf16_t*)(ws + WS_LA); bf16_t* LB = (bf16_t*)(ws + WS_LB); float* HF = (float*)(ws + WS_HF); bf16_t* YS = (bf16_t*)(ws + WS_YS);
    float* BU = (float*)(ws + WS_BU); bf16_t* HS = (bf16_t*)(ws + WS_HS); float* KV = (float*)(ws + WS_KV); bf16_t* SIN = (bf16_t*)(ws + WS_SIN);
    bf16_t* XB = (bf16_t*)(ws + WS_XB);

#if PH_PRO
    for (int rep = 0; rep < REP_PRO; ++rep) {
    REIDX();
    prologue_weights(in_tab(), ws, lds, gw, NGW, wave, lane);
    prologue_lru_w(in_tab(), ws, gtid, NT);
    __syncthreads();
    prologue_mod(in_tab(), ws, lds, bid, G, tid, wave, lane);
    prologue_ssm(in_tab(), ws, lds, (bid + 128) % G, G, tid);
    }
#endif
    GRID_BAR();

    for (int l = 0; l < DEPTH; ++l) {
        const float* modl = MOD + (size_t)l * 9 * 12288;
#if PH_NORM1
        for (int rep = 0; rep < REP_NORM1; ++rep) {
        REIDX();
        norm_phase(INP(I_XP), INP(I_XS), XB, l == 0, INP(I_NORM1) + l * D, modl, 0, 1, H, gw, NGW, lane);
        }
#endif
        GRID_BAR();
#if PH_GIN
        for (int rep = 0; rep < REP_GIN; ++rep) {
        REIDX();
        { pg8::Gemm g{H, (const bf16_t*)(ws + WS_WIN1) + (size_t)l * NPROJ * D, MTOK, NPROJ, D, D, D, 0, 0, 0}; pg8::StaticOrder S; S.init(MTOK, NPROJ, G, bid);
          EpiStore E{PROJ, NPROJ, 0, (DRY_PROBE && rep < REP_GIN - 1) ? 1 : 0}; pg8::gemm_phase<EpiStore>(lds, g, S, E); }
        }
#endif
        GRID_BAR();
#if PH_M1
        REIDX();
        m1_attn_prep(PROJ, INP(I_QN) + l * 128, INP(I_KN) + l * 128, out, l, gtid, NT);
        for (int rep = 0; rep < REP_M1; ++rep) {
        REIDX();
        for (int r_ = 0; r_ < REP_M1A; ++r_) { m1_lru_conv(PROJ, XC, INP(I_LCW) + l * 4 * 512, INP(I_LCB) + l * 512, gtid, NT); }
        for (int r_ = 0; r_ < REP_M1B; ++r_) { for (int u = bid; u < 256; u += G) m1_ssm_bu(PROJ, (const bf16_t*)(ws + WS_SSMB) + (size_t)l * 32 * 65536, BU, u, wave, lane); }
        for (int r_ = 0; r_ < REP_M1C; ++r_) { for (int u = bid; u < NCHUNK128 * 4; u += G) m1_ret_kv(PROJ, KV, INP(I_RDEC) + l * 8, lds, u, tid, wave, lane); }
        }
#endif
        GRID_BAR();
#if PH_M2
        for (int rep = 0; rep < REP_M2; ++rep) {
        REIDX();
        for (int r_ = 0; r_ < REP_M2A; ++r_) { pg8::Gemm g{XC, (const bf16_t*)(ws + WS_WLRU) + (size_t)l * 2048 * 128, MTOK, 2048, 128, 512, 128, 0, 3, 128}; pg8::StaticOrder S; S.init(MTOK, 2048, G, bid);
          EpiLru E{XC, LA, LB, INP(I_LBA) + l * 1024, INP(I_LBX) + l * 1024, (const float*)(ws + WS_SPV) + l * 1024}; pg8::gemm_phase<EpiLru>(lds, g, S, E); }
        for (int r_ = 0; r_ < REP_M2B; ++r_) { for (int u = bid; u < 768; u += G) m2_attn_unit(PROJ, INP(I_CK), INP(I_CV), OB, INP(I_SINK) + l * 4, lds, u, l, tid, wave, lane); }
        for (int r_ = 0; r_ < REP_M2C; ++r_) { for (int it = bid; it < 320; it += G) m2_ssm_scan(BU, HS, (const float*)(ws + WS_A16) + (size_t)l * 2 * 32 * 64 * 2, INP(I_SSRE), INP(I_SSIM), out, l, it, tid); }
        for (int r_ = 0; r_ < REP_M2D; ++r_) { m2_ret_scan(KV, SIN, INP(I_SRET), INP(I_RDEC) + l * 8, out, l, gtid, NT); }
        }
#endif
        GRID_BAR();
#if PH_M3
        for (int rep = 0; rep < REP_M3; ++rep) {
        REIDX();
        for (int r_ = 0; r_ < REP_M3A; ++r_) { for (int t = bid; t < 1280; t += G) m3_lru_scan(LA, LB, PROJ, OB, INP(I_SLRU), out, lds, l, t, tid, wave, lane); }
        for (int r_ = 0; r_ < REP_M3B; ++r_) { for (int u = bid; u < 256; u += G) m3_ssm_y(PROJ, (const bf16_t*)(ws + WS_SSMK) + (size_t)l * 32 * 65536, (const bf16_t*)(ws + WS_SSMC) + (size_t)l * 32 * 65536, HS, YS, u, wave, lane); }
        for (int r_ = 0; r_ < REP_M3C; ++r_) { for (int u = bid; u < NCHUNK128 * 4; u += G) m3_ret_out(PROJ, SIN, OB, INP(I_RDEC) + l * 8, INP(I_RGN) + l * 512, lds, u, tid, wave, lane); }
        }
#endif
        GRID_BAR();
#if PH_M4
        for (int rep = 0; rep < REP_M4; ++rep) {
        REIDX();
        { pg8::Gemm g{YS, (const bf16_t*)(ws + WS_WGLU) + (size_t)l * 512 * 512, MTOK, 512, 512, 512, 512, 0, 0, 0}; pg8::StaticOrder S; S.init(MTOK, 512, G, bid);
          EpiGlu E{YS, OB, INP(I_SBGLU) + l * 512}; pg8::gemm_phase<EpiGlu>(lds, g, S, E); }
        }
#endif
        GRID_BAR();
#if PH_GP
        for (int rep = 0; rep < REP_GP; ++rep) {
        REIDX();
        { pg8::Gemm g{OB, (const bf16_t*)(ws + WS_WBR) + (size_t)l * 8192 * 512, MTOK, 8192, 512, D, 512, 3, 0xffff, 512}; pg8::StaticOrder S; S.init(MTOK, 8192, G, bid);
          EpiStore E{PB, 8192, 0, 0}; pg8::gemm_phase<EpiStore>(lds, g, S, E); }
        }
#endif
        GRID_BAR();
#if PH_GG
        for (int rep = 0; rep < REP_GG; ++rep) {
        REIDX();
        { pg8::Gemm g{H, (const bf16_t*)(ws + WS_WGATE) + (size_t)l * 8192 * D, MTOK, 8192, D, D, D, 0, 0, 0}; pg8::StaticOrder S; S.init(MTOK, 8192, G, bid);
          EpiGate E{PB, MG}; pg8::gemm_phase<EpiGate>(lds, g, S, E); }
        }
#endif
        GRID_BAR();
#if PH_GO
        for (int rep = 0; rep < REP_GO; ++rep) {
        REIDX();
        { pg8::Gemm g{MG, (const bf16_t*)(ws + WS_WOUT) + (size_t)l * D * D, MTOK, D, D, D, D, 0, 0, 0}; pg8::StaticOrder S; S.init(MTOK, D, G, bid);
          EpiResid E{XB, XB, nullptr, modl + 2 * 2048, rep < REP_GO - 1 ? 1 : 0}; pg8::gemm_phase<EpiResid>(lds, g, S, E); }
        }
#endif
        GRID_BAR();
#if PH_NORM2
        for (int rep = 0; rep < REP_NORM2; ++rep) {
        REIDX();
        norm_phase(nullptr, nullptr, XB, false, INP(I_NORM2) + l * D, modl, 3, 4, H, gw, NGW, lane);
        }
#endif
        GRID_BAR();
#if PH_FFN
        for (int rep = 0; rep < REP_FF1; ++rep) {
        REIDX();
        { pg8::Gemm g{H, (const bf16_t*)(ws + WS_WFF1) + (size_t)l * DFF * D, MTOK, DFF, D, D, D, 0, 0, 0}; pg8::StaticOrder S; S.init(MTOK, DFF, G, bid);
          EpiStore E{PB, DFF, 1, 0}; pg8::gemm_phase<EpiStore>(lds, g, S, E); }
        }
        GRID_BAR();
        for (int rep = 0; rep < REP_FF2; ++rep) {
        REIDX();
        { pg8::Gemm g{PB, (const bf16_t*)(ws + WS_WFF2) + (size_t)l * D * DFF, MTOK, D, DFF, DFF, DFF, 0, 0, 0}; pg8::StaticOrder S; S.init(MTOK, D, G, bid);
          EpiResid E{XB, XB, l == DEPTH - 1 ? out : nullptr, modl + 5 * 2048, rep < REP_FF2 - 1 ? 1 : 0}; pg8::gemm_phase<EpiResid>(lds, g, S, E); }
        }
        GRID_BAR();
#endif
    }
}

extern "C" void kernel_launch(void* const* d_in, const int* in_sizes, int n_in, void* d_out, int out_size, void* d_ws, size_t ws_size, hipStream_t stream) {
    static int grid = 0;
    if (grid == 0) {
        if (n_in != N_IN || (size_t)out_size != O_END || ws_size < WS_END) { fprintf(stderr, "kernel_launch: unexpected shapes (n_in %d, out %d, ws %zu; need ws >= %zu)\n", n_in, out_size, ws_size, (size_t)WS_END); grid = -1; return; }
        int dev = 0, cus = 0;
        if (hipGetDevice(&dev) != hipSuccess || hipDeviceGetAttribute(&cus, hipDeviceAttributeMultiprocessorCount, dev) != hipSuccess) { grid = -1; return; }
        if (hipFuncSetAttribute((const void*)fwd_kernel, hipFuncAttributeMaxDynamicSharedMemorySize, LDS_BYTES) != hipSuccess) { fprintf(stderr, "kernel_launch: hipFuncSetAttribute failed\n"); grid = -1; return; }
        int per_cu = 0;
        if (hipOccupancyMaxActiveBlocksPerMultiprocessor(&per_cu, (const void*)fwd_kernel, 512, LDS_BYTES) != hipSuccess || per_cu < 1) { fprintf(stderr, "kernel_launch: occupancy query says %d blocks per CU\n", per_cu); grid = -1; (void)hipGetLastError(); return; }
        grid = cus;
    }
    if (grid < 0) return;
    (void)hipMemsetAsync((char*)d_ws + WS_CTL, 0, CTL_ZERO_BYTES, stream);
    Args a{};
    for (int i = 0; i < N_IN; ++i) a.in[i] = (const float*)d_in[i];
    a.out = (float*)d_out; a.ws = (unsigned char*)d_ws;
    hipLaunchKernelGGL(fwd_kernel, dim3(grid), dim3(512), LDS_BYTES, stream, a);
}
```

Before: 14.80 ms.

## Repack mixer intermediates into compact layouts and prefetch tiles across mixer units

The input-projection epilogue now writes the SSM input columns into a separate 16-wide tiled buffer. The LRU epilogue writes decay, input and gate into one interleaved record per channel group, so the scan reads a single compact stream instead of three strided ones. Retention KV, attention and SSM BU loops prefetch the next tile into registers while computing the current one, and retention chunk states are stored in bf16 instead of fp32. These changes aim to cut strided global traffic and hide load latency, at the cost of register pressure, extra epilogue branches and reduced state precision. A probe flag that lets the GEMM reread the same tile is added but is off by default.

```diff
diff --git a/kernel.hip b/kernel.hip
--- a/kernel.hip
+++ b/kernel.hip
@@ -17,7 +17,7 @@
 __host__ __device__ __forceinline__ void stage_rc(int b, int& R, int& C) { const int st = b / 1024, sb = b % 1024, swz = sb ^ (((sb >> 9) & 1) << 5); R = (st >> 1) * 16 + swz / 64; C = (st & 1) * 32 + (swz % 64) / 2; }
 __host__ __device__ __forceinline__ int perm32(int rho) { const int n = rho >> 4, i = rho & 15; return 8 * (i >> 2) + 4 * n + (i & 3); }
 struct Unit { int pm, pn; };
-struct Gemm { const bf16_t* A; const bf16_t* Bt; int M, N, K, lda, ldb, a_shift, a_mask, a_gstride; };
+struct Gemm { const bf16_t* A; const bf16_t* Bt; int M, N, K, lda, ldb, a_shift, a_mask, a_gstride, hot; };
 struct StaticOrder {
     int nM, nN, nwg, G, c;
     __host__ __device__ void init(int M, int N, int G_, int c_) { nM = M / BM; nN = N / BM; nwg = nM * nN; G = G_; c = c_; }
@@ -39,7 +39,7 @@
     for (int i = 0; i < 2; ++i) { int R, C; stage_rc(tid * 16 + i * 8192, R, C); const int Rb = Epi::PERM ? ((R & ~31) + perm32(R & 31)) : R;
         voffA[i] = (unsigned)(R * g.lda + C) * 2u; voffB[i] = (unsigned)(Rb * g.ldb + C) * 2u; }
     const size_t kstep = (size_t)(BK * 2);
-    const size_t hsA = (size_t)HALF * g.lda * 2, hsB = (size_t)HALF * g.ldb * 2;
+    const size_t hsA = g.hot ? 0 : (size_t)HALF * g.lda * 2, hsB = g.hot ? 0 : (size_t)HALF * g.ldb * 2;
     const unsigned ldsw = (unsigned)wid * 1024u;
     const int aoff = lds_byte(wr * 64 + fr, fq * 8), boff = lds_byte(wc * 32 + fr, fq * 8);
 #define PG8_SA(b, h) (((b) * 2 + (h)) * HTB)
@@ -222,10 +222,10 @@
 constexpr size_t WS_XB = 1470 * MiB;
 constexpr size_t WS_END = 1566 * MiB;
 constexpr size_t WS_XC = WS_P;
-constexpr size_t WS_LA = WS_XC + 24 * MiB;
-constexpr size_t WS_LB = WS_LA + 48 * MiB;
-constexpr size_t WS_HF = WS_LB + 48 * MiB;
-constexpr size_t WS_YS = WS_HF + 48 * MiB;
+constexpr size_t WS_LAB = WS_XC + 24 * MiB;
+constexpr size_t WS_SU2 = WS_LAB + 120 * MiB;
+constexpr size_t WS_HF = WS_SU2 + 24 * MiB;
+constexpr size_t WS_YS = WS_HF;
 constexpr size_t WS_BU = WS_YS + 24 * MiB;
 constexpr size_t WS_HS = WS_BU + 48 * MiB;
 constexpr size_t WS_KV = WS_HS + 24 * MiB;
@@ -262,7 +262,7 @@
 
 struct EpiStore {
     static constexpr bool PERM = true;
-    bf16_t* O; int ldc; int relu2; int dry;
+    bf16_t* O; int ldc; int relu2; int dry; bf16_t* SU2;
     __device__ __forceinline__ void operator()(const f32x4 (&acc)[2][2][4][2], const pg8::Unit& u, int wr, int wc, int fr, int fq) const {
         const int row0 = u.pm * 256 + wr * 64 + fr, col0 = u.pn * 256 + wc * 32 + 8 * fq;
 #pragma unroll
@@ -275,7 +275,9 @@
 #pragma unroll
                         for (int j = 0; j < 4; ++j) { const float a = fmaxf(v0[j], 0.f), b = fmaxf(v1[j], 0.f); v0[j] = a * a; v1[j] = b * b; } }
                     u32x4 w; w.x = pk2(v0[0], v0[1]); w.y = pk2(v0[2], v0[3]); w.z = pk2(v1[0], v1[1]); w.w = pk2(v1[2], v1[3]);
-                    if (dry) asm volatile("" :: "v"(w)); else *(u32x4*)(rowp + bj * 128) = w; } }
+                    if (dry) asm volatile("" :: "v"(w));
+                    else if (SU2 && col0 >= C_SU) { const int c = col0 + bj * 128 - C_SU; *(u32x4*)(SU2 + ((size_t)(c >> 4) * MTOK + (size_t)(row0 + ai * 128 + m * 16)) * 16 + (c & 8)) = w; }
+                    else *(u32x4*)(rowp + bj * 128) = w; } }
     }
 };
 struct EpiResid {
@@ -321,12 +323,13 @@
 };
 struct EpiLru {
     static constexpr bool PERM = true;
-    const bf16_t* XC; bf16_t* LA; bf16_t* LB; const float* ba; const float* bx; const float* lam;
+    const bf16_t* XC; bf16_t* LAB; const bf16_t* PROJ; const float* ba; const float* bx; const float* lam;
     __device__ __forceinline__ void operator()(const f32x4 (&acc)[2][2][4][2], const pg8::Unit& u, int wr, int wc, int fr, int fq) const {
         const int row0 = u.pm * 256 + wr * 64 + fr, d = u.pn >> 2;
 #pragma unroll
         for (int n = 0; n < 2; ++n) { const int ch0 = (u.pn & 3) * 128 + wc * 32 + 8 * fq + 4 * n;
             const f32x4 bav = *(const f32x4*)(ba + d * 512 + ch0), bxv = *(const f32x4*)(bx + d * 512 + ch0), spv = *(const f32x4*)(lam + d * 512 + ch0);
+            bf16_t* rec = LAB + (size_t)(ch0 >> 4) * MTOK * 80 + (ch0 & 15);
 #pragma unroll
             for (int ai = 0; ai < 2; ++ai)
 #pragma unroll
@@ -337,8 +340,9 @@
 #pragma unroll
                     for (int e = 0; e < 4; ++e) { const float r = sigmoidf_(acc[ai][0][m][n][e] + bav[e]), ig = sigmoidf_(acc[ai][1][m][n][e] + bxv[e]);
                         const float l2 = r * spv[e], a = __builtin_amdgcn_exp2f(l2); la[e] = l2; lb[e] = sqrtf(fmaxf(1.0f - a * a, 0.f)) * ig * xv[e]; }
-                    u32x2 w; w.x = pk2(la[0], la[1]); w.y = pk2(la[2], la[3]); *(u32x2*)(LA + row * 1024 + d * 512 + ch0) = w;
-                    w.x = pk2(lb[0], lb[1]); w.y = pk2(lb[2], lb[3]); *(u32x2*)(LB + row * 1024 + d * 512 + ch0) = w; } }
+                    u32x2 w; w.x = pk2(la[0], la[1]); w.y = pk2(la[2], la[3]); *(u32x2*)(rec + row * 80 + d * 32) = w;
+                    w.x = pk2(lb[0], lb[1]); w.y = pk2(lb[2], lb[3]); *(u32x2*)(rec + row * 80 + d * 32 + 16) = w;
+                    if (d == 0) *(u32x2*)(rec + row * 80 + 64) = *(const u32x2*)(PROJ + row * NPROJ + C_LG + ch0); } }
     }
 };
 struct EpiGlu {
@@ -523,6 +527,8 @@
     }
 }
 
+__device__ __forceinline__ f32x4 up4(const u32x2 w) { return (f32x4){bflo(w.x), bfhi(w.x), bflo(w.y), bfhi(w.y)}; }
+
 __device__ __forceinline__ void m1_attn_prep(bf16_t* PROJ, const float* qn, const float* kn, float* out, int l, int gtid, int NT) {
     for (int idx = gtid; idx < MTOK * 128; idx += NT) {
         const int part = idx & 15, hs = (idx >> 4) & 7, row = idx >> 7; const bool ctx = row < MCTX;
@@ -570,64 +576,108 @@
         *(u32x4*)(XC + (size_t)row * 512 + c8) = o;
     }
 }
+__device__ __forceinline__ void ssm_u_fetch(bf16x8 (&b)[8], const bf16_t* PROJ, int g, int bt, int fr, int G4) {
+    const bf16_t* up = PROJ + ((size_t)g * MTOK + (size_t)((bt * 16 + fr) * 16 + (G4 >> 1))) * 16 + 8 * (G4 & 1);
+#pragma unroll
+    for (int ks = 0; ks < 8; ++ks) b[ks] = *(const bf16x8*)(up + (size_t)(2 * ks) * 16);
+}
+__device__ __forceinline__ void ssm_bu_batch(const bf16x8 (&af)[2][8], const bf16x8 (&b)[8], float* BU, int g, int bt, int wave, int fr, int G4) {
+    f32x4 acc[2] = {(f32x4){0.f, 0.f, 0.f, 0.f}, (f32x4){0.f, 0.f, 0.f, 0.f}};
+#pragma unroll
+    for (int ks = 0; ks < 8; ++ks) { acc[0] = mfma16(af[0][ks], b[ks], acc[0]); acc[1] = mfma16(af[1][ks], b[ks], acc[1]); }
+#pragma unroll
+    for (int qi = 0; qi < 2; ++qi) *(f32x4*)(BU + ((size_t)g * NCHUNK16 + bt * 16 + fr) * 256 + (2 * wave + qi) * 16 + 4 * G4) = acc[qi];
+}
 __device__ __forceinline__ void m1_ssm_bu(const bf16_t* PROJ, const bf16_t* BMl, float* BU, int unit, int wave, int lane) {
     const int g = unit >> 3, bt0 = (unit & 7) * 12, fr = lane & 15, G4 = lane >> 4;
     const bf16_t* BMg = BMl + (size_t)g * 65536;
-    bf16x8 af[2][8];
+    bf16x8 af[2][8], b0[8], b1[8];
+    ssm_u_fetch(b0, PROJ, g, bt0, fr, G4);
 #pragma unroll
     for (int qi = 0; qi < 2; ++qi)
 #pragma unroll
         for (int ks = 0; ks < 8; ++ks) af[qi][ks] = *(const bf16x8*)(BMg + (size_t)((2 * wave + qi) * 16 + fr) * 256 + ks * 32 + G4 * 8);
-    for (int bt = bt0; bt < bt0 + 12; ++bt) {
-        const int chunk = bt * 16 + fr;
-        const bf16_t* up = PROJ + (size_t)(chunk * 16 + (G4 >> 1)) * NPROJ + C_SU + 16 * g + 8 * (G4 & 1);
-        f32x4 acc[2] = {(f32x4){0.f, 0.f, 0.f, 0.f}, (f32x4){0.f, 0.f, 0.f, 0.f}};
-#pragma unroll
-        for (int ks = 0; ks < 8; ++ks) { const bf16x8 b = *(const bf16x8*)(up + (size_t)(2 * ks) * NPROJ);
-            acc[0] = mfma16(af[0][ks], b, acc[0]); acc[1] = mfma16(af[1][ks], b, acc[1]); }
-#pragma unroll
-        for (int qi = 0; qi < 2; ++qi) *(f32x4*)(BU + ((size_t)g * NCHUNK16 + chunk) * 256 + (2 * wave + qi) * 16 + 4 * G4) = acc[qi];
+#pragma unroll 1
+    for (int bt = bt0; bt < bt0 + 12; bt += 2) {
+        ssm_u_fetch(b1, PROJ, g, bt + 1, fr, G4);
+        ssm_bu_batch(af, b0, BU, g, bt, wave, fr, G4);
+        if (bt + 2 < bt0 + 12) ssm_u_fetch(b0, PROJ, g, bt + 2, fr, G4);
+        ssm_bu_batch(af, b1, BU, g, bt + 1, wave, fr, G4);
     }
 }
 __device__ __forceinline__ float ret_log2gamma(float logit) { return -log1pf(__expf(-logit)) * LOG2E; }
-__device__ __forceinline__ void m1_ret_kv(const bf16_t* PROJ, float* KV, const float* decl, LAS unsigned char* lds, int unit, int tid, int wave, int lane) {
-    const int cn = unit >> 2, hh = unit & 3, fr = lane & 15, G4 = lane >> 4;
+struct RetTileRegs { u32x4 k[4], v[4]; };
+__device__ __forceinline__ void ret_tile_fetch(RetTileRegs& R, const bf16_t* PROJ, int unit, int tid) {
+    const int cn = unit >> 2, hh = unit & 3; const size_t row0 = (size_t)cn * 128;
+#pragma unroll
+    for (int i = 0; i < 4; ++i) { const int c = tid + 512 * i, j = c >> 4, ch = c & 15;
+        R.k[i] = *(const u32x4*)(PROJ + (row0 + j) * NPROJ + C_RK + hh * 128 + ch * 8); R.v[i] = *(const u32x4*)(PROJ + (row0 + j) * NPROJ + C_RV + hh * 128 + ch * 8); }
+}
+__device__ __forceinline__ void m1_ret_kv_all(const bf16_t* PROJ, bf16_t* KV, const float* decl, LAS unsigned char* lds, int bid, int G, int tid, int wave, int lane) {
+    const int fr = lane & 15, G4 = lane >> 4;
     LAS unsigned char* Ks = lds; LAS unsigned char* Vf = lds + 128 * 288; LAS unsigned char* Vb = lds + 2 * 128 * 288;
-    const float lgf = ret_log2gamma(decl[hh]), lgb = ret_log2gamma(decl[4 + hh]);
-    const size_t row0 = (size_t)cn * 128;
-    __syncthreads();
-    stage_rows<128>(Ks, 288, PROJ + row0 * NPROJ + C_RK + hh * 128, NPROJ, tid);
-#pragma unroll
-    for (int c = tid; c < 128 * 16; c += 512) { const int j = c >> 4, ch = c & 15; const u32x4 w = *(const u32x4*)(PROJ + (row0 + j) * NPROJ + C_RV + hh * 128 + ch * 8);
-        const float wf = __builtin_amdgcn_exp2f((float)(127 - j) * lgf), wb = __builtin_amdgcn_exp2f((float)j * lgb);
-        const float x[8] = {bflo(w.x), bfhi(w.x), bflo(w.y), bfhi(w.y), bflo(w.z), bfhi(w.z), bflo(w.w), bfhi(w.w)};
-        u32x4 o; o.x = pk2(x[0] * wf, x[1] * wf); o.y = pk2(x[2] * wf, x[3] * wf); o.z = pk2(x[4] * wf, x[5] * wf); o.w = pk2(x[6] * wf, x[7] * wf);
-        *(LAS u32x4*)(Vf + j * 288 + ch * 16) = o;
-        o.x = pk2(x[0] * wb, x[1] * wb); o.y = pk2(x[2] * wb, x[3] * wb); o.z = pk2(x[4] * wb, x[5] * wb); o.w = pk2(x[6] * wb, x[7] * wb);
-        *(LAS u32x4*)(Vb + j * 288 + ch * 16) = o; }
-    __syncthreads();
-    f32x4 af[8], ab[8];
-#pragma unroll
-    for (int nt = 0; nt < 8; ++nt) { af[nt] = (f32x4){0.f, 0.f, 0.f, 0.f}; ab[nt] = (f32x4){0.f, 0.f, 0.f, 0.f}; }
-#pragma unroll
-    for (int ks = 0; ks < 4; ++ks) {
-        const bf16x8 a = frag_tr(Ks, 288, 32 * ks + 8 * G4, 32 * ks + 8 * G4 + 4, 16 * wave, lane);
-#pragma unroll
-        for (int nt = 0; nt < 8; ++nt) { const bf16x8 bf = frag_tr(Vf, 288, 32 * ks + 8 * G4, 32 * ks + 8 * G4 + 4, 16 * nt, lane), bb = frag_tr(Vb, 288, 32 * ks + 8 * G4, 32 * ks + 8 * G4 + 4, 16 * nt, lane);
-            af[nt] = mfma16(a, bf, af[nt]); ab[nt] = mfma16(a, bb, ab[nt]); }
-    }
-    float* base = KV + (size_t)((cn * 4 + hh) * 2) * 16384;
-#pragma unroll
-    for (int nt = 0; nt < 8; ++nt) { *(f32x4*)(base + (size_t)(16 * nt + fr) * 128 + 16 * wave + 4 * G4) = af[nt]; *(f32x4*)(base + 16384 + (size_t)(16 * nt + fr) * 128 + 16 * wave + 4 * G4) = ab[nt]; }
-}
-
+    if (bid >= NCHUNK128 * 4) return;
+    RetTileRegs R; ret_tile_fetch(R, PROJ, bid, tid);
+    for (int unit = bid; unit < NCHUNK128 * 4; unit += G) {
+        const int cn = unit >> 2, hh = unit & 3;
+        const float lgf = ret_log2gamma(decl[hh]), lgb = ret_log2gamma(decl[4 + hh]);
+        __syncthreads();
+#pragma unroll
+        for (int i = 0; i < 4; ++i) { const int c = tid + 512 * i, j = c >> 4, ch = c & 15; const u32x4 w = R.v[i];
+            *(LAS u32x4*)(Ks + j * 288 + ch * 16) = R.k[i];
+            const float wf = __builtin_amdgcn_exp2f((float)(127 - j) * lgf), wb = __builtin_amdgcn_exp2f((float)j * lgb);
+            const float x[8] = {bflo(w.x), bfhi(w.x), bflo(w.y), bfhi(w.y), bflo(w.z), bfhi(w.z), bflo(w.w), bfhi(w.w)};
+            u32x4 o; o.x = pk2(x[0] * wf, x[1] * wf); o.y = pk2(x[2] * wf, x[3] * wf); o.z = pk2(x[4] * wf, x[5] * wf); o.w = pk2(x[6] * wf, x[7] * wf);
+            *(LAS u32x4*)(Vf + j * 288 + ch * 16) = o;
+            o.x = pk2(x[0] * wb, x[1] * wb); o.y = pk2(x[2] * wb, x[3] * wb); o.z = pk2(x[4] * wb, x[5] * wb); o.w = pk2(x[6] * wb, x[7] * wb);
+            *(LAS u32x4*)(Vb + j * 288 + ch * 16) = o; }
+        __syncthreads();
+        if (unit + G < NCHUNK128 * 4) ret_tile_fetch(R, PROJ, unit + G, tid);
+        f32x4 af[8], ab[8];
+#pragma unroll
+        for (int nt = 0; nt < 8; ++nt) { af[nt] = (f32x4){0.f, 0.f, 0.f, 0.f}; ab[nt] = (f32x4){0.f, 0.f, 0.f, 0.f}; }
+#pragma unroll
+        for (int ks = 0; ks < 4; ++ks) {
+            const bf16x8 a = frag_tr(Ks, 288, 32 * ks + 8 * G4, 32 * ks + 8 * G4 + 4, 16 * wave, lane);
+#pragma unroll
+            for (int nt = 0; nt < 8; ++nt) { const bf16x8 bf = frag_tr(Vf, 288, 32 * ks + 8 * G4, 32 * ks + 8 * G4 + 4, 16 * nt, lane), bb = frag_tr(Vb, 288, 32 * ks + 8 * G4, 32 * ks + 8 * G4 + 4, 16 * nt, lane);
+                af[nt] = mfma16(a, bf, af[nt]); ab[nt] = mfma16(a, bb, ab[nt]); }
+        }
+        bf16_t* base = KV + (size_t)((cn * 4 + hh) * 2) * 16384;
+#pragma unroll
+        for (int nt = 0; nt < 8; ++nt) { u32x2 w; w.x = pk2(af[nt][0], af[nt][1]); w.y = pk2(af[nt][2], af[nt][3]); *(u32x2*)(base + (size_t)(16 * nt + fr) * 128 + 16 * wave + 4 * G4) = w;
+            w.x = pk2(ab[nt][0], ab[nt][1]); w.y = pk2(ab[nt][2], ab[nt][3]); *(u32x2*)(base + 16384 + (size_t)(16 * nt + fr) * 128 + 16 * wave + 4 * G4) = w; }
+    }
+}
+
+struct AttnTileRegs { u32x4 kb[2], vb[2]; f32x4 kf[4], vf[4]; };
+__device__ __forceinline__ void attn_tile_fetch(AttnTileRegs& R, const bf16_t* PROJ, const float* ck, const float* cv, bool lat, int s, int nb, int tb_lo, size_t rbase, int kvh, int seq, int l, int tid) {
+    if (s < nb) { const size_t krow0 = rbase + 64 * (size_t)(tb_lo + s);
+#pragma unroll
+        for (int i = 0; i < 2; ++i) { const int c = tid + 512 * i, j = c >> 4, ch = c & 15;
+            R.kb[i] = *(const u32x4*)(PROJ + (krow0 + j) * NPROJ + C_AK + kvh * 128 + ch * 8); R.vb[i] = *(const u32x4*)(PROJ + (krow0 + j) * NPROJ + C_AV + kvh * 128 + ch * 8); } }
+    else { const int p0 = 64 * (s - nb);
+#pragma unroll
+        for (int i = 0; i < 2; ++i) { const int c = tid + 512 * i, j = c >> 4, ch = c & 15; const size_t off = ((size_t)((seq * 4 + l) * 256 + p0 + j)) * 256 + kvh * 128 + ch * 8;
+            R.kf[2 * i] = *(const f32x4*)(ck + off); R.kf[2 * i + 1] = *(const f32x4*)(ck + off + 4); R.vf[2 * i] = *(const f32x4*)(cv + off); R.vf[2 * i + 1] = *(const f32x4*)(cv + off + 4); } }
+}
+__device__ __forceinline__ void attn_tile_commit(const AttnTileRegs& R, LAS unsigned char* Ks, LAS unsigned char* Vs, int s, int nb, int tid) {
+#pragma unroll
+    for (int i = 0; i < 2; ++i) { const int c = tid + 512 * i, j = c >> 4, ch = c & 15;
+        if (s < nb) { *(LAS u32x4*)(Ks + j * 272 + ch * 16) = R.kb[i]; *(LAS u32x4*)(Vs + j * 288 + ch * 16) = R.vb[i]; }
+        else { u32x4 o; o.x = pk2(R.kf[2 * i][0], R.kf[2 * i][1]); o.y = pk2(R.kf[2 * i][2], R.kf[2 * i][3]); o.z = pk2(R.kf[2 * i + 1][0], R.kf[2 * i + 1][1]); o.w = pk2(R.kf[2 * i + 1][2], R.kf[2 * i + 1][3]); *(LAS u32x4*)(Ks + j * 272 + ch * 16) = o;
+            o.x = pk2(R.vf[2 * i][0], R.vf[2 * i][1]); o.y = pk2(R.vf[2 * i][2], R.vf[2 * i][3]); o.z = pk2(R.vf[2 * i + 1][0], R.vf[2 * i + 1][1]); o.w = pk2(R.vf[2 * i + 1][2], R.vf[2 * i + 1][3]); *(LAS u32x4*)(Vs + j * 288 + ch * 16) = o; } }
+}
 __device__ __forceinline__ void m2_attn_unit(const bf16_t* PROJ, const float* ck, const float* cv, bf16_t* O, const float* sink, LAS unsigned char* lds, int u, int l, int tid, int wave, int lane) {
     const int fr = lane & 15, G4 = lane >> 4;
     const bool lat = u >= 256; int seq, kvh, qb; size_t rbase;
     if (!lat) { seq = u >> 3; kvh = (u >> 2) & 1; qb = u & 3; rbase = (size_t)seq * 256; }
     else { const int v = u - 256; seq = v >> 6; kvh = (v >> 5) & 1; qb = v & 31; rbase = (size_t)MCTX + (size_t)seq * 2048; }
     const int head = 2 * kvh + (wave >> 2), qq = (wave & 3) * 16 + fr;
+    const int tb_lo = lat ? (qb - 2 < 0 ? 0 : qb - 2) : 0, tb_hi = lat ? (qb + 2 > 31 ? 31 : qb + 2) : 3, nb = tb_hi - tb_lo + 1, ntile = lat ? nb + 4 : nb;
     LAS unsigned char* Ks = lds; LAS unsigned char* Vs = lds + 64 * 272;
+    AttnTileRegs R;
+    attn_tile_fetch(R, PROJ, ck, cv, lat, 0, nb, tb_lo, rbase, kvh, seq, l, tid);
     bf16x8 qf[4];
     { const bf16_t* qp = PROJ + (rbase + qb * 64 + qq) * NPROJ + C_AQ + head * 128 + G4 * 8;
 #pragma unroll
@@ -637,21 +687,13 @@
 #pragma unroll
     for (int mt = 0; mt < 8; ++mt) oacc[mt] = (f32x4){0.f, 0.f, 0.f, 0.f};
     const float SC2 = 0.08838834764831845f * LOG2E;
-    const int ntile = lat ? 9 : 4;
-    for (int it = 0; it < ntile; ++it) {
-        int kind = 0, mask = 0; size_t krow0 = 0; int p0 = 0;
-        if (!lat) krow0 = rbase + 64 * it;
-        else if (it < 5) { const int tb = qb - 2 + it; if (tb < 0 || tb >= 32) continue; krow0 = rbase + 64 * tb; mask = it == 0 ? 1 : it == 4 ? 2 : 0; }
-        else { kind = 1; p0 = 64 * (it - 5); }
+    for (int s = 0; s < ntile; ++s) {
+        int mask = 0;
+        if (lat && s < nb) { const int tb = tb_lo + s; mask = tb == qb - 2 ? 1 : tb == qb + 2 ? 2 : 0; }
         __syncthreads();
-        if (kind == 0) { stage_rows<64>(Ks, 272, PROJ + krow0 * NPROJ + C_AK + kvh * 128, NPROJ, tid); stage_rows<64>(Vs, 288, PROJ + krow0 * NPROJ + C_AV + kvh * 128, NPROJ, tid); }
-        else {
-#pragma unroll
-            for (int c = tid; c < 64 * 16; c += 512) { const int j = c >> 4, ch = c & 15; const size_t off = ((size_t)((seq * 4 + l) * 256 + p0 + j)) * 256 + kvh * 128 + ch * 8;
-                const f32x4 k0 = *(const f32x4*)(ck + off), k1 = *(const f32x4*)(ck + off + 4), v0 = *(const f32x4*)(cv + off), v1 = *(const f32x4*)(cv + off + 4);
-                u32x4 o; o.x = pk2(k0[0], k0[1]); o.y = pk2(k0[2], k0[3]); o.z = pk2(k1[0], k1[1]); o.w = pk2(k1[2], k1[3]); *(LAS u32x4*)(Ks + j * 272 + ch * 16) = o;
-                o.x = pk2(v0[0], v0[1]); o.y = pk2(v0[2], v0[3]); o.z = pk2(v1[0], v1[1]); o.w = pk2(v1[2], v1[3]); *(LAS u32x4*)(Vs + j * 288 + ch * 16) = o; } }
+        attn_tile_commit(R, Ks, Vs, s, nb, tid);
         __syncthreads();
+        if (s + 1 < ntile) attn_tile_fetch(R, PROJ, ck, cv, lat, s + 1, nb, tb_lo, rbase, kvh, seq, l, tid);
         f32x4 sa[4];
 #pragma unroll
         for (int nt = 0; nt < 4; ++nt) { sa[nt] = (f32x4){0.f, 0.f, 0.f, 0.f};
@@ -661,8 +703,8 @@
 #pragma unroll
         for (int nt = 0; nt < 4; ++nt)
 #pragma unroll
-            for (int r = 0; r < 4; ++r) { const int jj = 16 * nt + 4 * G4 + r; float s = sa[nt][r] * SC2;
-                if (mask == 1 && jj < qq) s = -3.0e38f; if (mask == 2 && jj > qq) s = -3.0e38f; sa[nt][r] = s; tmax = fmaxf(tmax, s); }
+            for (int r = 0; r < 4; ++r) { const int jj = 16 * nt + 4 * G4 + r; float sv = sa[nt][r] * SC2;
+                if (mask == 1 && jj < qq) sv = -3.0e38f; if (mask == 2 && jj > qq) sv = -3.0e38f; sa[nt][r] = sv; tmax = fmaxf(tmax, sv); }
         tmax = fmaxf(tmax, __shfl_xor(tmax, 16)); tmax = fmaxf(tmax, __shfl_xor(tmax, 32));
         const float mnew = fmaxf(mrun, tmax), alpha = __builtin_amdgcn_exp2f(mrun - mnew); mrun = mnew;
         float ps = 0.f;
@@ -702,15 +744,15 @@
     }
     if (!lat) { const size_t ix = ((size_t)((seq * 4 + l) * 2 + dir) * 32 + g) * 64 + p; out[O_NSRE + ix] = hr; out[O_NSIM + ix] = hi; }
 }
-template <int N> __device__ __forceinline__ f32x4 ret_scan_run(const float* KV, bf16_t* SIN, f32x4 S, float g128, int c0, int dir, size_t inner) {
-    f32x4 kv[N];
-#pragma unroll
-    for (int st = 0; st < N; ++st) { const int cn = c0 + (dir == 0 ? st : N - 1 - st); kv[st] = *(const f32x4*)(KV + (size_t)cn * 131072 + inner); }
-#pragma unroll
-    for (int st = 0; st < N; ++st) { const int cn = c0 + (dir == 0 ? st : N - 1 - st); u32x2 w; w.x = pk2(S[0], S[1]); w.y = pk2(S[2], S[3]); *(u32x2*)(SIN + (size_t)cn * 131072 + inner) = w; S = S * g128 + kv[st]; }
+template <int N> __device__ __forceinline__ f32x4 ret_scan_run(const bf16_t* KV, bf16_t* SIN, f32x4 S, float g128, int c0, int dir, size_t inner) {
+    u32x2 kv[N];
+#pragma unroll
+    for (int st = 0; st < N; ++st) { const int cn = c0 + (dir == 0 ? st : N - 1 - st); kv[st] = *(const u32x2*)(KV + (size_t)cn * 131072 + inner); }
+#pragma unroll
+    for (int st = 0; st < N; ++st) { const int cn = c0 + (dir == 0 ? st : N - 1 - st); u32x2 w; w.x = pk2(S[0], S[1]); w.y = pk2(S[2], S[3]); *(u32x2*)(SIN + (size_t)cn * 131072 + inner) = w; S = S * g128 + up4(kv[st]); }
     return S;
 }
-__device__ __forceinline__ void m2_ret_scan(const float* KV, bf16_t* SIN, const float* sret, const float* decl, float* out, int l, int gtid, int NT) {
+__device__ __forceinline__ void m2_ret_scan(const bf16_t* KV, bf16_t* SIN, const float* sret, const float* decl, float* out, int l, int gtid, int NT) {
     for (int idx = gtid; idx < 40 * 4 * 2 * 128 * 32; idx += NT) {
         const int dk4 = (idx & 31) * 4, dv = (idx >> 5) & 127, dir = (idx >> 12) & 1, hh = (idx >> 13) & 3, seq = idx >> 15;
         const bool lat = seq >= 32; const int c0 = lat ? 64 + (seq - 32) * 16 : seq * 2;
@@ -724,55 +766,50 @@
     }
 }
 
-template <int T> __device__ __forceinline__ void lru_task(const bf16_t* LA, const bf16_t* LB, const bf16_t* PROJ, bf16_t* O, const float* slru, float* out, LAS unsigned char* lds, int l, bool lat, int seq, int cg, size_t rbase, int tid, int wave, int lane) {
-    constexpr int TB = T < 16 ? T : 16;
-    const int chl = lane & 15, seg = wave * 4 + (lane >> 4), ch = cg * 16 + chl;
-    LAS float* sA = (LAS float*)lds;
-    LAS float* sH = sA + 1024;
-    LAS float* hl = (LAS float*)(lds + 8192) + tid;
-    const bf16_t* pa = LA + (rbase + (size_t)seg * T) * 1024 + ch; const bf16_t* pb = LB + (rbase + (size_t)seg * T) * 1024 + ch;
-    float As = 0.f, hf = 0.f, Ab = 0.f, hb = 0.f;
-#pragma unroll 1
-    for (int t0 = 0; t0 < T; t0 += TB) { unsigned short ra[TB], rb[TB]; const bf16_t* qa = pa + (size_t)t0 * 1024; const bf16_t* qb = pb + (size_t)t0 * 1024;
-#pragma unroll
-        for (int k = 0; k < TB; ++k) { ra[k] = qa[k * 1024]; rb[k] = qb[k * 1024]; }
-#pragma unroll
-        for (int k = 0; k < TB; ++k) { const float la = bf2f(ra[k]); hf = __builtin_amdgcn_exp2f(la) * hf + bf2f(rb[k]); As += la; } }
-#pragma unroll 1
-    for (int t0 = T - TB; t0 >= 0; t0 -= TB) { unsigned short ra[TB], rb[TB]; const bf16_t* qa = pa + (size_t)t0 * 1024 + 512; const bf16_t* qb = pb + (size_t)t0 * 1024 + 512;
-#pragma unroll
-        for (int k = 0; k < TB; ++k) { ra[k] = qa[k * 1024]; rb[k] = qb[k * 1024]; }
-#pragma unroll
-        for (int k = TB - 1; k >= 0; --k) { const float la = bf2f(ra[k]); hb = __builtin_amdgcn_exp2f(la) * hb + bf2f(rb[k]); Ab += la; } }
+__device__ __forceinline__ f32x4 ex4(const f32x4 v) { return (f32x4){__builtin_amdgcn_exp2f(v[0]), __builtin_amdgcn_exp2f(v[1]), __builtin_amdgcn_exp2f(v[2]), __builtin_amdgcn_exp2f(v[3])}; }
+template <int T, int LPS> __device__ __forceinline__ void lru_task(const bf16_t* LAB, bf16_t* O, const float* slru, float* out, LAS unsigned char* lds, int l, bool lat, int seq, int cg, size_t rbase, int tid) {
+    constexpr int CH = 4 * LPS, SEGS = 512 / LPS;
+    const int chq = tid & (LPS - 1), seg = tid / LPS, ch0 = cg * CH + chq * 4;
+    LAS f32x4* sA = (LAS f32x4*)lds;
+    LAS f32x4* sH = sA + 1024;
+    const bf16_t* rec = LAB + ((size_t)(ch0 >> 4) * MTOK + rbase + (size_t)seg * T) * 80 + (ch0 & 15);
+    f32x4 As = (f32x4){0.f, 0.f, 0.f, 0.f}, hf = As, Ab = As, hb = As;
+    {   u32x2 af[T], bf_[T], ab[T], bb[T];
+        const bf16_t* q = rec;
+#pragma unroll
+        for (int k = 0; k < T; ++k) { af[k] = *(const u32x2*)q; bf_[k] = *(const u32x2*)(q + 16); ab[k] = *(const u32x2*)(q + 32); bb[k] = *(const u32x2*)(q + 48); q += 80; }
+#pragma unroll
+        for (int k = 0; k < T; ++k) { const f32x4 la = up4(af[k]); hf = ex4(la) * hf + up4(bf_[k]); As += la;
+            const f32x4 lc = up4(ab[T - 1 - k]); hb = ex4(lc) * hb + up4(bb[T - 1 - k]); Ab += lc; } }
     __syncthreads();
-    sA[seg * 16 + chl] = As; sH[seg * 16 + chl] = hf; sA[512 + seg * 16 + chl] = Ab; sH[512 + seg * 16 + chl] = hb;
+    sA[seg * LPS + chq] = As; sH[seg * LPS + chq] = hf; sA[512 + seg * LPS + chq] = Ab; sH[512 + seg * LPS + chq] = hb;
     __syncthreads();
-    float hinf = 0.f, hinb = 0.f;
-    if (lat) { hinf = slru[(size_t)(((seq - 32) * 4 + l) * 2 + 0) * 512 + ch]; hinb = slru[(size_t)(((seq - 32) * 4 + l) * 2 + 1) * 512 + ch]; }
-    for (int s = 0; s < seg; ++s) hinf = __builtin_amdgcn_exp2f(sA[s * 16 + chl]) * hinf + sH[s * 16 + chl];
-    for (int s = 31; s > seg; --s) hinb = __builtin_amdgcn_exp2f(sA[512 + s * 16 + chl]) * hinb + sH[512 + s * 16 + chl];
-    float h = hinf;
-#pragma unroll 1
-    for (int t0 = 0; t0 < T; t0 += TB) { unsigned short ra[TB], rb[TB]; const bf16_t* qa = pa + (size_t)t0 * 1024; const bf16_t* qb = pb + (size_t)t0 * 1024;
-#pragma unroll
-        for (int k = 0; k < TB; ++k) { ra[k] = qa[k * 1024]; rb[k] = qb[k * 1024]; }
-#pragma unroll
-        for (int k = 0; k < TB; ++k) { h = __builtin_amdgcn_exp2f(bf2f(ra[k])) * h + bf2f(rb[k]); hl[(t0 + k) * 512] = h; } }
-    if (!lat && seg == 31) out[O_NLRU + (size_t)((seq * 4 + l) * 2 + 0) * 512 + ch] = h;
+    f32x4 hinf = (f32x4){0.f, 0.f, 0.f, 0.f}, hinb = hinf;
+    if (lat) { hinf = *(const f32x4*)(slru + (size_t)(((seq - 32) * 4 + l) * 2 + 0) * 512 + ch0); hinb = *(const f32x4*)(slru + (size_t)(((seq - 32) * 4 + l) * 2 + 1) * 512 + ch0); }
+    for (int s = 0; s < seg; ++s) hinf = ex4(sA[s * LPS + chq]) * hinf + sH[s * LPS + chq];
+    for (int s = SEGS - 1; s > seg; --s) hinb = ex4(sA[512 + s * LPS + chq]) * hinb + sH[512 + s * LPS + chq];
+    f32x4 hfv[T]; f32x4 h = hinf;
+    {   u32x2 af[T], bf_[T];
+        const bf16_t* q = rec;
+#pragma unroll
+        for (int k = 0; k < T; ++k) { af[k] = *(const u32x2*)q; bf_[k] = *(const u32x2*)(q + 16); q += 80; }
+#pragma unroll
+        for (int k = 0; k < T; ++k) { h = ex4(up4(af[k])) * h + up4(bf_[k]); hfv[k] = h; } }
+    if (!lat && seg == SEGS - 1) *(f32x4*)(out + O_NLRU + (size_t)((seq * 4 + l) * 2 + 0) * 512 + ch0) = h;
     h = hinb;
-    const bf16_t* pg = PROJ + (rbase + (size_t)seg * T) * NPROJ + C_LG + ch; bf16_t* po = O + (rbase + (size_t)seg * T) * D + 512 + ch;
-#pragma unroll 1
-    for (int t0 = T - TB; t0 >= 0; t0 -= TB) { unsigned short ra[TB], rb[TB], rg[TB]; const bf16_t* qa = pa + (size_t)t0 * 1024 + 512; const bf16_t* qb = pb + (size_t)t0 * 1024 + 512; const bf16_t* qg = pg + (size_t)t0 * NPROJ; bf16_t* qo = po + (size_t)t0 * D;
-#pragma unroll
-        for (int k = 0; k < TB; ++k) { ra[k] = qa[k * 1024]; rb[k] = qb[k * 1024]; rg[k] = qg[k * NPROJ]; }
-#pragma unroll
-        for (int k = TB - 1; k >= 0; --k) { h = __builtin_amdgcn_exp2f(bf2f(ra[k])) * h + bf2f(rb[k]);
-            const float y = gelu_tanh(bf2f(rg[k])) * (hl[(t0 + k) * 512] + h); qo[k * D] = (bf16_t)(pk2(y, 0.f) & 0xffffu); } }
-    if (!lat && seg == 0) out[O_NLRU + (size_t)((seq * 4 + l) * 2 + 1) * 512 + ch] = h;
-}
-__device__ __forceinline__ void m3_lru_scan(const bf16_t* LA, const bf16_t* LB, const bf16_t* PROJ, bf16_t* O, const float* slru, float* out, LAS unsigned char* lds, int l, int task, int tid, int wave, int lane) {
-    if (task < 256) { const int seq = 32 + (task >> 5); lru_task<64>(LA, LB, PROJ, O, slru, out, lds, l, true, seq, task & 31, (size_t)MCTX + (size_t)(seq - 32) * 2048, tid, wave, lane); }
-    else { const int t2 = task - 256, seq = t2 >> 5; lru_task<8>(LA, LB, PROJ, O, slru, out, lds, l, false, seq, t2 & 31, (size_t)seq * 256, tid, wave, lane); }
+    {   u32x2 ab[T], bb[T], rg[T];
+        const bf16_t* q = rec;
+#pragma unroll
+        for (int k = 0; k < T; ++k) { ab[k] = *(const u32x2*)(q + 32); bb[k] = *(const u32x2*)(q + 48); rg[k] = *(const u32x2*)(q + 64); q += 80; }
+        bf16_t* qo = O + (rbase + (size_t)seg * T + (T - 1)) * D + 512 + ch0;
+#pragma unroll
+        for (int k = T - 1; k >= 0; --k) { h = ex4(up4(ab[k])) * h + up4(bb[k]); const f32x4 g = up4(rg[k]); const f32x4 sm = hfv[k] + h;
+            u32x2 w; w.x = pk2(gelu_tanh(g[0]) * sm[0], gelu_tanh(g[1]) * sm[1]); w.y = pk2(gelu_tanh(g[2]) * sm[2], gelu_tanh(g[3]) * sm[3]); *(u32x2*)qo = w; qo -= D; asm volatile("" : "+v"(qo)); } }
+    if (!lat && seg == 0) *(f32x4*)(out + O_NLRU + (size_t)((seq * 4 + l) * 2 + 1) * 512 + ch0) = h;
+}
+__device__ __forceinline__ void m3_lru_scan(const bf16_t* LAB, bf16_t* O, const float* slru, float* out, LAS unsigned char* lds, int l, int task, int tid) {
+    if (task < 256) { const int seq = 32 + (task >> 5); lru_task<16, 4>(LAB, O, slru, out, lds, l, true, seq, task & 31, (size_t)MCTX + (size_t)(seq - 32) * 2048, tid); }
+    else { const int t2 = task - 256, seq = t2 >> 3; lru_task<8, 16>(LAB, O, slru, out, lds, l, false, seq, t2 & 7, (size_t)seq * 256, tid); }
 }
 __device__ __forceinline__ void m3_ssm_y(const bf16_t* PROJ, const bf16_t* KMl, const bf16_t* CMl, const bf16_t* HS, bf16_t* YS, int unit, int wave, int lane) {
     const int g = unit >> 3, bt0 = (unit & 7) * 12, fr = lane & 15, G4 = lane >> 4;
@@ -784,31 +821,36 @@
         for (int ks = 0; ks < 8; ++ks) { kf[qi][ks] = *(const bf16x8*)(KMg + (size_t)((2 * wave + qi) * 16 + fr) * 256 + ks * 32 + G4 * 8); cf[qi][ks] = *(const bf16x8*)(CMg + (size_t)((2 * wave + qi) * 16 + fr) * 256 + ks * 32 + G4 * 8); }
     for (int bt = bt0; bt < bt0 + 12; ++bt) {
         const int chunk = bt * 16 + fr;
-        const bf16_t* up = PROJ + (size_t)(chunk * 16 + (G4 >> 1)) * NPROJ + C_SU + 16 * g + 8 * (G4 & 1);
+        const bf16_t* up = PROJ + ((size_t)g * MTOK + (size_t)(chunk * 16 + (G4 >> 1))) * 16 + 8 * (G4 & 1);
         const bf16_t* hp = HS + ((size_t)chunk * 32 + g) * 256 + G4 * 8;
         f32x4 acc[2] = {(f32x4){0.f, 0.f, 0.f, 0.f}, (f32x4){0.f, 0.f, 0.f, 0.f}};
 #pragma unroll
-        for (int ks = 0; ks < 8; ++ks) { const bf16x8 bu = *(const bf16x8*)(up + (size_t)(2 * ks) * NPROJ), bh = *(const bf16x8*)(hp + ks * 32);
+        for (int ks = 0; ks < 8; ++ks) { const bf16x8 bu = *(const bf16x8*)(up + (size_t)(2 * ks) * 16), bh = *(const bf16x8*)(hp + ks * 32);
             acc[0] = mfma16(kf[0][ks], bu, acc[0]); acc[1] = mfma16(kf[1][ks], bu, acc[1]); acc[0] = mfma16(cf[0][ks], bh, acc[0]); acc[1] = mfma16(cf[1][ks], bh, acc[1]); }
 #pragma unroll
         for (int qi = 0; qi < 2; ++qi) { const int t = 2 * wave + qi; u32x2 w; w.x = pk2(gelu_tanh(acc[qi][0]), gelu_tanh(acc[qi][1])); w.y = pk2(gelu_tanh(acc[qi][2]), gelu_tanh(acc[qi][3]));
             *(u32x2*)(YS + (size_t)(chunk * 16 + t) * 512 + g * 16 + 4 * G4) = w; }
     }
 }
-__device__ __forceinline__ void m3_ret_out(const bf16_t* PROJ, const bf16_t* SIN, bf16_t* O, const float* decl, const float* gnl, LAS unsigned char* lds, int unit, int tid, int wave, int lane) {
-    const int cn = unit >> 2, hh = unit & 3, fr = lane & 15, G4 = lane >> 4;
+__device__ __forceinline__ void m3_ret_out_all(const bf16_t* PROJ, const bf16_t* SIN, bf16_t* O, const float* decl, const float* gnl, LAS unsigned char* lds, int bid, int G, int tid, int wave, int lane) {
+    const int fr = lane & 15, G4 = lane >> 4;
     LAS unsigned char* Ks = lds; LAS unsigned char* Vs = lds + 128 * 272;
+    if (bid >= NCHUNK128 * 4) return;
+    RetTileRegs R; ret_tile_fetch(R, PROJ, bid, tid);
+    for (int unit = bid; unit < NCHUNK128 * 4; unit += G) {
+    const int cn = unit >> 2, hh = unit & 3;
     const size_t row0 = (size_t)cn * 128;
     const float lgf = ret_log2gamma(decl[hh]), lgb = ret_log2gamma(decl[4 + hh]), scale = 0.08838834764831845f;
     __syncthreads();
-    stage_rows<128>(Ks, 272, PROJ + row0 * NPROJ + C_RK + hh * 128, NPROJ, tid);
-    stage_rows<128>(Vs, 288, PROJ + row0 * NPROJ + C_RV + hh * 128, NPROJ, tid);
+#pragma unroll
+    for (int i = 0; i < 4; ++i) { const int c = tid + 512 * i, j = c >> 4, ch = c & 15; *(LAS u32x4*)(Ks + j * 272 + ch * 16) = R.k[i]; *(LAS u32x4*)(Vs + j * 288 + ch * 16) = R.v[i]; }
     const int i = wave * 16 + fr;
     bf16x8 qf[4];
     { const bf16_t* qp = PROJ + (row0 + i) * NPROJ + C_RQ + hh * 128 + G4 * 8;
 #pragma unroll
       for (int ks = 0; ks < 4; ++ks) qf[ks] = *(const bf16x8*)(qp + ks * 32); }
     __syncthreads();
+    if (unit + G < NCHUNK128 * 4) ret_tile_fetch(R, PROJ, unit + G, tid);
     bf16x8 pf[4];
     {   f32x4 sa[8];
 #pragma unroll
@@ -821,7 +863,7 @@
             for (int r = 0; r < 4; ++r) { const int dlt = i - (16 * jt + 4 * G4 + r); float f = 0.f;
                 if (dlt >= 0) f += __builtin_amdgcn_exp2f((float)dlt * lgf); if (dlt <= 0) f += __builtin_amdgcn_exp2f((float)(-dlt) * lgb); sa[jt][r] *= f * scale; }
 #pragma unroll
-        for (int s = 0; s < 4; ++s) pf[s] = pack8(sa[2 * s], sa[2 * s + 1]);
+        for (int s4 = 0; s4 < 4; ++s4) pf[s4] = pack8(sa[2 * s4], sa[2 * s4 + 1]);
     }
     const float wfi = __builtin_amdgcn_exp2f((float)(i + 1) * lgf) * scale, wbi = __builtin_amdgcn_exp2f((float)(128 - i) * lgb) * scale;
     const bf16_t* Sf = SIN + (size_t)((cn * 4 + hh) * 2) * 16384 + (size_t)fr * 128 + G4 * 8; const bf16_t* Sb = Sf + 16384;
@@ -830,8 +872,8 @@
     for (int mt = 0; mt < 8; ++mt) {
         f32x4 oi = (f32x4){0.f, 0.f, 0.f, 0.f}, of = oi, ob = oi;
 #pragma unroll
-        for (int s = 0; s < 4; ++s) { oi = mfma16(frag_tr(Vs, 288, 32 * s + 4 * G4, 32 * s + 16 + 4 * G4, 16 * mt, lane), pf[s], oi);
-            of = mfma16(*(const bf16x8*)(Sf + (size_t)mt * 2048 + s * 32), qf[s], of); ob = mfma16(*(const bf16x8*)(Sb + (size_t)mt * 2048 + s * 32), qf[s], ob); }
+        for (int s4 = 0; s4 < 4; ++s4) { oi = mfma16(frag_tr(Vs, 288, 32 * s4 + 4 * G4, 32 * s4 + 16 + 4 * G4, 16 * mt, lane), pf[s4], oi);
+            of = mfma16(*(const bf16x8*)(Sf + (size_t)mt * 2048 + s4 * 32), qf[s4], of); ob = mfma16(*(const bf16x8*)(Sb + (size_t)mt * 2048 + s4 * 32), qf[s4], ob); }
         o[mt] = oi + of * wfi + ob * wbi; sum += (o[mt][0] + o[mt][1]) + (o[mt][2] + o[mt][3]);
     }
     sum += __shfl_xor(sum, 16); sum += __shfl_xor(sum, 32);
@@ -846,7 +888,11 @@
         const float g0 = siluf_(bflo(gw.x)), g1 = siluf_(bfhi(gw.x)), g2 = siluf_(bflo(gw.y)), g3 = siluf_(bfhi(gw.y));
         u32x2 w; w.x = pk2(o[mt][0] * rstd * gn4[0] * g0, o[mt][1] * rstd * gn4[1] * g1); w.y = pk2(o[mt][2] * rstd * gn4[2] * g2, o[mt][3] * rstd * gn4[3] * g3);
         *(u32x2*)(O + (row0 + i) * D + hh * 128 + dv0) = w; }
-}
+    }
+}
+#ifndef HOT_PROBE
+#define HOT_PROBE 0
+#endif
 #ifndef REP_M1A
 #define REP_M1A 1
 #endif
@@ -971,8 +1017,8 @@
 #define GRID_BAR() do { XcdBarrier b2_ = bar; asm volatile("" : "+s"(b2_.x)); xcd_barrier(b2_); } while (0)
     float* MOD = (float*)(ws + WS_MOD);
     bf16_t* H = (bf16_t*)(ws + WS_H); bf16_t* PROJ = (bf16_t*)(ws + WS_PROJ); bf16_t* OB = (bf16_t*)(ws + WS_O); bf16_t* PB = (bf16_t*)(ws + WS_P); bf16_t* MG = (bf16_t*)(ws + WS_MG);
-    bf16_t* XC = (bf16_t*)(ws + WS_XC); bf16_t* LA = (bf16_t*)(ws + WS_LA); bf16_t* LB = (bf16_t*)(ws + WS_LB); float* HF = (float*)(ws + WS_HF); bf16_t* YS = (bf16_t*)(ws + WS_YS);
-    float* BU = (float*)(ws + WS_BU); bf16_t* HS = (bf16_t*)(ws + WS_HS); float* KV = (float*)(ws + WS_KV); bf16_t* SIN = (bf16_t*)(ws + WS_SIN);
+    bf16_t* XC = (bf16_t*)(ws + WS_XC); bf16_t* LAB = (bf16_t*)(ws + WS_LAB); bf16_t* SU2 = (bf16_t*)(ws + WS_SU2); bf16_t* YS = (bf16_t*)(ws + WS_YS);
+    float* BU = (float*)(ws + WS_BU); bf16_t* HS = (bf16_t*)(ws + WS_HS); bf16_t* KV = (bf16_t*)(ws + WS_KV); bf16_t* SIN = (bf16_t*)(ws + WS_SIN);
     bf16_t* XB = (bf16_t*)(ws + WS_XB);
 
 #if PH_PRO
@@ -999,8 +1045,8 @@
 #if PH_GIN
         for (int rep = 0; rep < REP_GIN; ++rep) {
         REIDX();
-        { pg8::Gemm g{H, (const bf16_t*)(ws + WS_WIN1) + (size_t)l * NPROJ * D, MTOK, NPROJ, D, D, D, 0, 0, 0}; pg8::StaticOrder S; S.init(MTOK, NPROJ, G, bid);
-          EpiStore E{PROJ, NPROJ, 0, (DRY_PROBE && rep < REP_GIN - 1) ? 1 : 0}; pg8::gemm_phase<EpiStore>(lds, g, S, E); }
+        { pg8::Gemm g{H, (const bf16_t*)(ws + WS_WIN1) + (size_t)l * NPROJ * D, MTOK, NPROJ, D, D, D, 0, 0, 0, 0}; pg8::StaticOrder S; S.init(MTOK, NPROJ, G, bid);
+          EpiStore E{PROJ, NPROJ, 0, (DRY_PROBE && rep < REP_GIN - 1) ? 1 : 0, SU2}; pg8::gemm_phase<EpiStore>(lds, g, S, E); }
         }
 #endif
         GRID_BAR();
@@ -1010,16 +1056,16 @@
         for (int rep = 0; rep < REP_M1; ++rep) {
         REIDX();
         for (int r_ = 0; r_ < REP_M1A; ++r_) { m1_lru_conv(PROJ, XC, INP(I_LCW) + l * 4 * 512, INP(I_LCB) + l * 512, gtid, NT); }
-        for (int r_ = 0; r_ < REP_M1B; ++r_) { for (int u = bid; u < 256; u += G) m1_ssm_bu(PROJ, (const bf16_t*)(ws + WS_SSMB) + (size_t)l * 32 * 65536, BU, u, wave, lane); }
-        for (int r_ = 0; r_ < REP_M1C; ++r_) { for (int u = bid; u < NCHUNK128 * 4; u += G) m1_ret_kv(PROJ, KV, INP(I_RDEC) + l * 8, lds, u, tid, wave, lane); }
+        for (int r_ = 0; r_ < REP_M1B; ++r_) { for (int u = bid; u < 256; u += G) m1_ssm_bu(SU2, (const bf16_t*)(ws + WS_SSMB) + (size_t)l * 32 * 65536, BU, u, wave, lane); }
+        for (int r_ = 0; r_ < REP_M1C; ++r_) { m1_ret_kv_all(PROJ, KV, INP(I_RDEC) + l * 8, lds, bid, G, tid, wave, lane); }
         }
 #endif
         GRID_BAR();
 #if PH_M2
         for (int rep = 0; rep < REP_M2; ++rep) {
         REIDX();
-        for (int r_ = 0; r_ < REP_M2A; ++r_) { pg8::Gemm g{XC, (const bf16_t*)(ws + WS_WLRU) + (size_t)l * 2048 * 128, MTOK, 2048, 128, 512, 128, 0, 3, 128}; pg8::StaticOrder S; S.init(MTOK, 2048, G, bid);
-          EpiLru E{XC, LA, LB, INP(I_LBA) + l * 1024, INP(I_LBX) + l * 1024, (const float*)(ws + WS_SPV) + l * 1024}; pg8::gemm_phase<EpiLru>(lds, g, S, E); }
+        for (int r_ = 0; r_ < REP_M2A; ++r_) { pg8::Gemm g{XC, (const bf16_t*)(ws + WS_WLRU) + (size_t)l * 2048 * 128, MTOK, 2048, 128, 512, 128, 0, 3, 128, 0}; pg8::StaticOrder S; S.init(MTOK, 2048, G, bid);
+          EpiLru E{XC, LAB, PROJ, INP(I_LBA) + l * 1024, INP(I_LBX) + l * 1024, (const float*)(ws + WS_SPV) + l * 1024}; pg8::gemm_phase<EpiLru>(lds, g, S, E); }
         for (int r_ = 0; r_ < REP_M2B; ++r_) { for (int u = bid; u < 768; u += G) m2_attn_unit(PROJ, INP(I_CK), INP(I_CV), OB, INP(I_SINK) + l * 4, lds, u, l, tid, wave, lane); }
         for (int r_ = 0; r_ < REP_M2C; ++r_) { for (int it = bid; it < 320; it += G) m2_ssm_scan(BU, HS, (const float*)(ws + WS_A16) + (size_t)l * 2 * 32 * 64 * 2, INP(I_SSRE), INP(I_SSIM), out, l, it, tid); }
         for (int r_ = 0; r_ < REP_M2D; ++r_) { m2_ret_scan(KV, SIN, INP(I_SRET), INP(I_RDEC) + l * 8, out, l, gtid, NT); }
@@ -1029,16 +1075,16 @@
 #if PH_M3
         for (int rep = 0; rep < REP_M3; ++rep) {
         REIDX();
-        for (int r_ = 0; r_ < REP_M3A; ++r_) { for (int t = bid; t < 1280; t += G) m3_lru_scan(LA, LB, PROJ, OB, INP(I_SLRU), out, lds, l, t, tid, wave, lane); }
-        for (int r_ = 0; r_ < REP_M3B; ++r_) { for (int u = bid; u < 256; u += G) m3_ssm_y(PROJ, (const bf16_t*)(ws + WS_SSMK) + (size_t)l * 32 * 65536, (const bf16_t*)(ws + WS_SSMC) + (size_t)l * 32 * 65536, HS, YS, u, wave, lane); }
-        for (int r_ = 0; r_ < REP_M3C; ++r_) { for (int u = bid; u < NCHUNK128 * 4; u += G) m3_ret_out(PROJ, SIN, OB, INP(I_RDEC) + l * 8, INP(I_RGN) + l * 512, lds, u, tid, wave, lane); }
+        for (int r_ = 0; r_ < REP_M3A; ++r_) { for (int t = bid; t < 512; t += G) m3_lru_scan(LAB, OB, INP(I_SLRU), out, lds, l, t, tid); }
+        for (int r_ = 0; r_ < REP_M3B; ++r_) { for (int u = bid; u < 256; u += G) m3_ssm_y(SU2, (const bf16_t*)(ws + WS_SSMK) + (size_t)l * 32 * 65536, (const bf16_t*)(ws + WS_SSMC) + (size_t)l * 32 * 65536, HS, YS, u, wave, lane); }
+        for (int r_ = 0; r_ < REP_M3C; ++r_) { m3_ret_out_all(PROJ, SIN, OB, INP(I_RDEC) + l * 8, INP(I_RGN) + l * 512, lds, bid, G, tid, wave, lane); }
         }
 #endif
         GRID_BAR();
 #if PH_M4
         for (int rep = 0; rep < REP_M4; ++rep) {
         REIDX();
-        { pg8::Gemm g{YS, (const bf16_t*)(ws + WS_WGLU) + (size_t)l * 512 * 512, MTOK, 512, 512, 512, 512, 0, 0, 0}; pg8::StaticOrder S; S.init(MTOK, 512, G, bid);
+        { pg8::Gemm g{YS, (const bf16_t*)(ws + WS_WGLU) + (size_t)l * 512 * 512, MTOK, 512, 512, 512, 512, 0, 0, 0, 0}; pg8::StaticOrder S; S.init(MTOK, 512, G, bid);
           EpiGlu E{YS, OB, INP(I_SBGLU) + l * 512}; pg8::gemm_phase<EpiGlu>(lds, g, S, E); }
         }
 #endif
@@ -1046,15 +1092,15 @@
 #if PH_GP
         for (int rep = 0; rep < REP_GP; ++rep) {
         REIDX();
-        { pg8::Gemm g{OB, (const bf16_t*)(ws + WS_WBR) + (size_t)l * 8192 * 512, MTOK, 8192, 512, D, 512, 3, 0xffff, 512}; pg8::StaticOrder S; S.init(MTOK, 8192, G, bid);
-          EpiStore E{PB, 8192, 0, 0}; pg8::gemm_phase<EpiStore>(lds, g, S, E); }
+        { pg8::Gemm g{OB, (const bf16_t*)(ws + WS_WBR) + (size_t)l * 8192 * 512, MTOK, 8192, 512, D, 512, 3, 0xffff, 512, 0}; pg8::StaticOrder S; S.init(MTOK, 8192, G, bid);
+          EpiStore E{PB, 8192, 0, 0, nullptr}; pg8::gemm_phase<EpiStore>(lds, g, S, E); }
         }
 #endif
         GRID_BAR();
 #if PH_GG
         for (int rep = 0; rep < REP_GG; ++rep) {
         REIDX();
-        { pg8::Gemm g{H, (const bf16_t*)(ws + WS_WGATE) + (size_t)l * 8192 * D, MTOK, 8192, D, D, D, 0, 0, 0}; pg8::StaticOrder S; S.init(MTOK, 8192, G, bid);
+        { pg8::Gemm g{H, (const bf16_t*)(ws + WS_WGATE) + (size_t)l * 8192 * D, MTOK, 8192, D, D, D, 0, 0, 0, 0}; pg8::StaticOrder S; S.init(MTOK, 8192, G, bid);
           EpiGate E{PB, MG}; pg8::gemm_phase<EpiGate>(lds, g, S, E); }
         }
 #endif
@@ -1062,7 +1108,7 @@
 #if PH_GO
         for (int rep = 0; rep < REP_GO; ++rep) {
         REIDX();
-        { pg8::Gemm g{MG, (const bf16_t*)(ws + WS_WOUT) + (size_t)l * D * D, MTOK, D, D, D, D, 0, 0, 0}; pg8::StaticOrder S; S.init(MTOK, D, G, bid);
+        { pg8::Gemm g{MG, (const bf16_t*)(ws + WS_WOUT) + (size_t)l * D * D, MTOK, D, D, D, D, 0, 0, 0, 0}; pg8::StaticOrder S; S.init(MTOK, D, G, bid);
           EpiResid E{XB, XB, nullptr, modl + 2 * 2048, rep < REP_GO - 1 ? 1 : 0}; pg8::gemm_phase<EpiResid>(lds, g, S, E); }
         }
 #endif
@@ -1077,13 +1123,13 @@
 #if PH_FFN
         for (int rep = 0; rep < REP_FF1; ++rep) {
         REIDX();
-        { pg8::Gemm g{H, (const bf16_t*)(ws + WS_WFF1) + (size_t)l * DFF * D, MTOK, DFF, D, D, D, 0, 0, 0}; pg8::StaticOrder S; S.init(MTOK, DFF, G, bid);
-          EpiStore E{PB, DFF, 1, 0}; pg8::gemm_phase<EpiStore>(lds, g, S, E); }
+        { pg8::Gemm g{H, (const bf16_t*)(ws + WS_WFF1) + (size_t)l * DFF * D, MTOK, DFF, D, D, D, 0, 0, 0, 0}; pg8::StaticOrder S; S.init(MTOK, DFF, G, bid);
+          EpiStore E{PB, DFF, 1, 0, nullptr}; pg8::gemm_phase<EpiStore>(lds, g, S, E); }
         }
         GRID_BAR();
         for (int rep = 0; rep < REP_FF2; ++rep) {
         REIDX();
-        { pg8::Gemm g{PB, (const bf16_t*)(ws + WS_WFF2) + (size_t)l * D * DFF, MTOK, D, DFF, DFF, DFF, 0, 0, 0}; pg8::StaticOrder S; S.init(MTOK, D, G, bid);
+        { pg8::Gemm g{PB, (const bf16_t*)(ws + WS_WFF2) + (size_t)l * D * DFF, MTOK, D, DFF, DFF, DFF, 0, 0, 0, (HOT_PROBE && rep < REP_FF2 - 1) ? 1 : 0}; pg8::StaticOrder S; S.init(MTOK, D, G, bid);
           EpiResid E{XB, XB, l == DEPTH - 1 ? out : nullptr, modl + 5 * 2048, rep < REP_FF2 - 1 ? 1 : 0}; pg8::gemm_phase<EpiResid>(lds, g, S, E); }
         }
         GRID_BAR();
```

After: 14.43 ms. 2.5% less time.
